# Optimization experiments

Measured on AMD Instinct MI355X. Metric: run time of the kernel, lower is better.

## Reference

```python
import jax
import jax.numpy as jnp
from jax import lax


D_MODEL = 4096
BATCH = 2
SEQ = 8192
DEPTH = 2

HEAD_DIM = 128
MIX_WIDTH = D_MODEL
A_HEADS = MIX_WIDTH // (2 * HEAD_DIM)
B_HEADS = MIX_WIDTH // (2 * HEAD_DIM)
A_WIDTH = A_HEADS * HEAD_DIM
B_WIDTH = B_HEADS * HEAD_DIM
HGRN_CHUNK = 64
SB_Q_BLOCK = 128
NSA_HEADS = MIX_WIDTH // HEAD_DIM
NSA_KV_HEADS = 4
NSA_GROUP = NSA_HEADS // NSA_KV_HEADS
KV_WIDTH = NSA_KV_HEADS * HEAD_DIM
CMP_LEN = 32
CMP_STRIDE = 16
SLC_LEN = 64
SLC_TOP = 16
WINDOW = 512
NSA_Q_BLOCK = 64
N_MEM = 256
XA_HEADS = 4
XA_WIDTH = XA_HEADS * HEAD_DIM
D_FF = ((8 * D_MODEL // 3 + 255) // 256) * 256
CONV_W = 3
ROPE_THETA = 10000.0
DN_ALPHA = (2 * DEPTH) ** 0.25
DN_BETA = (8 * DEPTH) ** -0.25
N_EVEN = (DEPTH + 1) // 2
N_ODD = DEPTH // 2
LN_EPS = 1e-5
RMS_EPS = 1e-6
NEG_INF = -1e30
FORCE_SCORE = 1e9


def layer_norm(x, g, b):
    xf = x.astype(jnp.float32)
    mu = jnp.mean(xf, axis=-1, keepdims=True)
    var = jnp.mean(jnp.square(xf - mu), axis=-1, keepdims=True)
    y = (xf - mu) * lax.rsqrt(var + LN_EPS) * g.astype(jnp.float32) + b.astype(jnp.float32)
    return y.astype(x.dtype)


def rope(t, pos):
    half = t.shape[-1] // 2
    inv_freq = ROPE_THETA ** (-jnp.arange(half, dtype=jnp.float32) / half)
    ang = pos.astype(jnp.float32)[:, None] * inv_freq[None, :]
    cos = jnp.cos(ang)[None, :, None, :]
    sin = jnp.sin(ang)[None, :, None, :]
    tf = t.astype(jnp.float32)
    t1, t2 = tf[..., :half], tf[..., half:]
    return jnp.concatenate([t1 * cos - t2 * sin, t2 * cos + t1 * sin], axis=-1).astype(t.dtype)


def masked_softmax(s, mask):
    s = jnp.where(mask, s, NEG_INF)
    return jnp.where(mask, jax.nn.softmax(s, axis=-1), 0.0)


def hgrn2_chunked(q, f_logit, i, lb):
    B, S, H, Dk = q.shape
    Dv = i.shape[-1]
    C = HGRN_CHUNK
    NC = S // C
    zf = f_logit.astype(jnp.float32)
    log_f = jnp.log(lb + (1.0 - lb) * jax.nn.sigmoid(zf))
    k = (1.0 - lb) * jax.nn.sigmoid(-zf)

    def chunks(t):
        return t.reshape(B, NC, C, H, t.shape[-1]).transpose(1, 0, 3, 2, 4)

    qc = chunks(q.astype(jnp.float32))
    kc = chunks(k)
    vc = chunks(i.astype(jnp.float32))
    bc = jnp.cumsum(chunks(log_f), axis=3)
    causal = jnp.tril(jnp.ones((C, C), dtype=bool))[:, :, None]

    def step(state, inp):
        q_, k_, v_, b_ = inp
        diff = b_[:, :, :, None, :] - b_[:, :, None, :, :]
        decay = jnp.exp(jnp.where(causal, diff, -jnp.inf))
        scores = jnp.einsum('bhtd,bhtsd->bhts', q_, decay * k_[:, :, None, :, :])
        o = jnp.einsum('bhts,bhsv->bhtv', scores, v_)
        o = o + jnp.einsum('bhtd,bhdv->bhtv', q_ * jnp.exp(b_), state)
        b_last = b_[:, :, -1, :]
        k_dec = k_ * jnp.exp(b_last[:, :, None, :] - b_)
        state = state * jnp.exp(b_last)[..., None] + jnp.einsum('bhsd,bhsv->bhdv', k_dec, v_)
        return state, o

    state0 = jnp.zeros((B, H, Dk, Dv), jnp.float32)
    _, o = lax.scan(step, state0, (qc, kc, vc, bc))
    return o.transpose(1, 0, 3, 2, 4).reshape(B, S, H, Dv)


def stick_breaking_attention(q, k, v):
    B, S, H, Dh = q.shape
    nb = S // SB_Q_BLOCK
    scale = Dh ** -0.5
    key_pos = jnp.arange(S)
    qb = q.reshape(B, nb, SB_Q_BLOCK, H, Dh).transpose(1, 0, 3, 2, 4)

    def block(args):
        q_blk, bi = args
        z = jnp.einsum('bhqd,bshd->bhqs', q_blk, k, preferred_element_type=jnp.float32) * scale
        t = bi * SB_Q_BLOCK + jnp.arange(SB_Q_BLOCK)
        mask = key_pos[None, :] < t[:, None]
        log_1m = jnp.where(mask, jax.nn.log_sigmoid(-z), 0.0)
        rev = lax.cumsum(log_1m, axis=3, reverse=True) - log_1m
        w = jnp.where(mask, jnp.exp(jax.nn.log_sigmoid(z) + rev), 0.0)
        return jnp.einsum('bhqs,bshd->bqhd', w.astype(v.dtype), v)

    out = lax.map(block, (qb, jnp.arange(nb)))
    return out.transpose(1, 0, 2, 3, 4).reshape(B, S, H, Dh)


def hgrn_stickbreak_mixer(h, w_in, lb, norm_w, w_out):
    B, S, _ = h.shape
    proj = h @ w_in
    cuts = [A_WIDTH, 2 * A_WIDTH, 3 * A_WIDTH, 4 * A_WIDTH, 4 * A_WIDTH + B_WIDTH, 4 * A_WIDTH + 2 * B_WIDTH]
    a_q, a_f, a_i, a_g, b_q, b_k, b_v = jnp.split(proj, cuts, axis=-1)

    def heads(t, n):
        return t.reshape(B, S, n, HEAD_DIM)

    o_a = hgrn2_chunked(heads(a_q, A_HEADS), heads(a_f, A_HEADS), heads(a_i, A_HEADS),
                        lb.reshape(A_HEADS, HEAD_DIM))
    gate = jax.nn.silu(heads(a_g, A_HEADS).astype(jnp.float32))
    o_a = o_a * lax.rsqrt(jnp.mean(jnp.square(o_a), axis=-1, keepdims=True) + RMS_EPS) \
        * norm_w.astype(jnp.float32) * gate
    o_b = stick_breaking_attention(heads(b_q, B_HEADS), heads(b_k, B_HEADS), heads(b_v, B_HEADS))
    o = jnp.concatenate([o_a.astype(h.dtype).reshape(B, S, A_WIDTH), o_b.reshape(B, S, B_WIDTH)], axis=-1)
    return o @ w_out


def compress_blocks(t, pos_emb, w1, w2, n_cmp):
    idx = jnp.arange(n_cmp)[:, None] * CMP_STRIDE + jnp.arange(CMP_LEN)[None, :]
    blocks = t[:, idx] + pos_emb[None, None, :, None, :]
    hid = jax.nn.gelu(jnp.einsum('bnlgd,lde->bnge', blocks, w1), approximate=False)
    return jnp.einsum('bnge,ef->bngf', hid, w2)


def nsa_mixer(h, w_in, cmp_pos, cmp_w1, cmp_w2, w_out, pos):
    B, S, _ = h.shape
    G, R, Dh = NSA_KV_HEADS, NSA_GROUP, HEAD_DIM
    scale = Dh ** -0.5
    proj = h @ w_in
    q_w = NSA_HEADS * Dh
    cuts = [q_w + j * KV_WIDTH for j in range(7)]
    q, kc, vc, ks, vs, kw, vw, gl = jnp.split(proj, cuts, axis=-1)
    q = q.reshape(B, S, NSA_HEADS, Dh)
    q_nope = q.reshape(B, S, G, R, Dh)
    q_rot = rope(q, pos).reshape(B, S, G, R, Dh)
    kc, vc, ks, vs, kw, vw = [t.reshape(B, S, G, Dh) for t in (kc, vc, ks, vs, kw, vw)]
    ks = rope(ks, pos)
    kw = rope(kw, pos)
    gates = jax.nn.sigmoid(gl.astype(jnp.float32)).reshape(B, S, G, R, 3)

    n_cmp = (S - CMP_LEN) // CMP_STRIDE + 1
    k_cmp = compress_blocks(kc, cmp_pos[0], cmp_w1[0], cmp_w2[0], n_cmp)
    v_cmp = compress_blocks(vc, cmp_pos[1], cmp_w1[1], cmp_w2[1], n_cmp)
    cmp_start = jnp.arange(n_cmp) * CMP_STRIDE
    cmp_end = cmp_start + CMP_LEN - 1
    n_slc = S // SLC_LEN
    n_top = min(SLC_TOP, n_slc)
    slc_start = jnp.arange(n_slc) * SLC_LEN
    overlap = ((cmp_start[:, None] < slc_start[None, :] + SLC_LEN)
               & (cmp_start[:, None] + CMP_LEN > slc_start[None, :])).astype(jnp.float32)
    k_blocks = ks.reshape(B, n_slc, SLC_LEN, G, Dh).transpose(0, 3, 1, 2, 4)
    v_blocks = vs.reshape(B, n_slc, SLC_LEN, G, Dh).transpose(0, 3, 1, 2, 4)
    b_ix = jnp.arange(B)[:, None, None, None]
    g_ix = jnp.arange(G)[None, :, None, None]
    kw_pad = jnp.pad(kw, ((0, 0), (WINDOW, 0), (0, 0), (0, 0)))
    vw_pad = jnp.pad(vw, ((0, 0), (WINDOW, 0), (0, 0), (0, 0)))
    QB = NSA_Q_BLOCK
    nb = S // QB

    def block(bi):
        q0 = bi * QB
        t = q0 + jnp.arange(QB)
        qr = lax.dynamic_slice_in_dim(q_rot, q0, QB, axis=1)
        qn = lax.dynamic_slice_in_dim(q_nope, q0, QB, axis=1)
        gt = lax.dynamic_slice_in_dim(gates, q0, QB, axis=1)
        s_c = jnp.einsum('bqgrd,bngd->bgrqn', qn, k_cmp, preferred_element_type=jnp.float32) * scale
        p_c = masked_softmax(s_c, cmp_end[None, :] <= t[:, None])
        o_c = jnp.einsum('bgrqn,bngd->bqgrd', p_c.astype(v_cmp.dtype), v_cmp)
        imp = jnp.einsum('bgrqn,nj->bgqj', p_c, overlap)
        cur = t // SLC_LEN
        j = jnp.arange(n_slc)
        forced = (j[None, :] == 0) | (j[None, :] == cur[:, None]) | (j[None, :] == cur[:, None] - 1)
        allowed = j[None, :] * SLC_LEN <= t[:, None]
        score = jnp.where(forced, FORCE_SCORE, jnp.where(allowed, imp, -1.0))
        _, idx = lax.top_k(score, n_top)
        k_sel = k_blocks[b_ix, g_ix, idx]
        v_sel = v_blocks[b_ix, g_ix, idx]
        tok = idx[..., None] * SLC_LEN + jnp.arange(SLC_LEN)
        smask = (tok <= t[None, None, :, None, None]).reshape(B, G, 1, QB, n_top * SLC_LEN)
        s_s = jnp.einsum('bqgrd,bgqkld->bgrqkl', qr, k_sel, preferred_element_type=jnp.float32) * scale
        p_s = masked_softmax(s_s.reshape(B, G, R, QB, n_top * SLC_LEN), smask)
        o_s = jnp.einsum('bgrqkl,bgqkld->bqgrd',
                         p_s.reshape(B, G, R, QB, n_top, SLC_LEN).astype(v_sel.dtype), v_sel)
        kwb = lax.dynamic_slice_in_dim(kw_pad, q0, QB + WINDOW, axis=1)
        vwb = lax.dynamic_slice_in_dim(vw_pad, q0, QB + WINDOW, axis=1)
        kp = q0 - WINDOW + jnp.arange(QB + WINDOW)
        wmask = (kp[None, :] >= 0) & (kp[None, :] <= t[:, None]) & (kp[None, :] > t[:, None] - WINDOW)
        s_w = jnp.einsum('bqgrd,bkgd->bgrqk', qr, kwb, preferred_element_type=jnp.float32) * scale
        p_w = masked_softmax(s_w, wmask)
        o_w = jnp.einsum('bgrqk,bkgd->bqgrd', p_w.astype(vwb.dtype), vwb)
        out = gt[..., 0:1] * o_c + gt[..., 1:2] * o_s + gt[..., 2:3] * o_w
        return out.astype(h.dtype)

    o = lax.map(block, jnp.arange(nb))
    o = o.transpose(1, 0, 2, 3, 4, 5).reshape(B, S, NSA_HEADS * Dh)
    return o @ w_out


def memory_cross_attention(h, mem, w_q, w_kv, w_o):
    B, S, _ = h.shape
    q = (h @ w_q).reshape(B, S, XA_HEADS, HEAD_DIM)
    kv = (mem @ w_kv).reshape(mem.shape[0], mem.shape[1], 2, XA_HEADS, HEAD_DIM)
    k, v = kv[:, :, 0], kv[:, :, 1]
    s = jnp.einsum('bshd,bmhd->bhsm', q, k, preferred_element_type=jnp.float32) * HEAD_DIM ** -0.5
    p = jax.nn.softmax(s, axis=-1)
    o = jnp.einsum('bhsm,bmhd->bshd', p.astype(v.dtype), v).reshape(B, S, XA_WIDTH)
    return o @ w_o


def conv_glu_ffn(h, w_up, conv_w, w_down):
    S = h.shape[1]
    a, u = jnp.split(h @ w_up, 2, axis=-1)
    a_pad = jnp.pad(a, ((0, 0), (CONV_W - 1, 0), (0, 0)))
    c = conv_w[CONV_W - 1] * a
    for tap in range(CONV_W - 1):
        c = c + conv_w[tap] * a_pad[:, tap:tap + S]
    return (jax.nn.gelu(c, approximate=False) * u) @ w_down


def setup_inputs(seed: int = 0) -> dict:
    key = jax.random.key(seed)
    ks = jax.random.split(key, 20)
    D = D_MODEL
    ab_in = 4 * A_WIDTH + 3 * B_WIDTH
    nsa_in = NSA_HEADS * HEAD_DIM + 6 * KV_WIDTH + 3 * NSA_HEADS

    def nrm(k, shape, s):
        return jax.random.normal(k, shape, jnp.float32) * s

    return {
        'x': nrm(ks[0], (BATCH, SEQ, D), 1.0),
        'mem': nrm(ks[1], (BATCH, N_MEM, D), 1.0),
        'ab_w_in': nrm(ks[2], (N_EVEN, D, ab_in), D ** -0.5),
        'hgrn_lb': nrm(ks[3], (N_EVEN + 1, A_WIDTH), 0.1),
        'hgrn_norm_w': 1.0 + nrm(ks[4], (N_EVEN, HEAD_DIM), 0.02),
        'ab_w_out': nrm(ks[5], (N_EVEN, A_WIDTH + B_WIDTH, D), DN_BETA * (A_WIDTH + B_WIDTH) ** -0.5),
        'nsa_w_in': nrm(ks[6], (N_ODD, D, nsa_in), D ** -0.5),
        'nsa_cmp_pos': nrm(ks[7], (N_ODD, 2, CMP_LEN, HEAD_DIM), 0.1),
        'nsa_cmp_w1': nrm(ks[8], (N_ODD, 2, CMP_LEN, HEAD_DIM, HEAD_DIM), (CMP_LEN * HEAD_DIM) ** -0.5),
        'nsa_cmp_w2': nrm(ks[9], (N_ODD, 2, HEAD_DIM, HEAD_DIM), HEAD_DIM ** -0.5),
        'nsa_w_out': nrm(ks[10], (N_ODD, NSA_HEADS * HEAD_DIM, D), DN_BETA * (NSA_HEADS * HEAD_DIM) ** -0.5),
        'xa_w_q': nrm(ks[11], (DEPTH, D, XA_WIDTH), D ** -0.5),
        'xa_w_kv': nrm(ks[12], (DEPTH, D, 2 * XA_WIDTH), D ** -0.5),
        'xa_w_o': nrm(ks[13], (DEPTH, XA_WIDTH, D), DN_BETA * XA_WIDTH ** -0.5),
        'ffn_w_up': nrm(ks[14], (DEPTH, D, 2 * D_FF), D ** -0.5),
        'ffn_conv': nrm(ks[15], (DEPTH, CONV_W, D_FF), CONV_W ** -0.5),
        'ffn_w_down': nrm(ks[16], (DEPTH, D_FF, D), DN_BETA * D_FF ** -0.5),
        'ln_g': 1.0 + nrm(ks[17], (DEPTH, 3, D), 0.02),
        'ln_b': nrm(ks[18], (DEPTH, 3, D), 0.02),
    }


def reference(x, mem, ab_w_in, hgrn_lb, hgrn_norm_w, ab_w_out, nsa_w_in, nsa_cmp_pos, nsa_cmp_w1,
              nsa_cmp_w2, nsa_w_out, xa_w_q, xa_w_kv, xa_w_o, ffn_w_up, ffn_conv, ffn_w_down, ln_g, ln_b):
    S = x.shape[1]
    pos = jnp.arange(S)
    lb_all = jnp.cumsum(jax.nn.softmax(hgrn_lb.astype(jnp.float32), axis=0), axis=0)
    h = x
    for layer in range(DEPTH):
        if layer % 2 == 0:
            e = layer // 2
            mix = hgrn_stickbreak_mixer(h, ab_w_in[e], lb_all[e], hgrn_norm_w[e], ab_w_out[e])
        else:
            o = layer // 2
            mix = nsa_mixer(h, nsa_w_in[o], nsa_cmp_pos[o], nsa_cmp_w1[o], nsa_cmp_w2[o], nsa_w_out[o], pos)
        h = layer_norm(DN_ALPHA * h + mix, ln_g[layer, 0], ln_b[layer, 0])
        h = layer_norm(DN_ALPHA * h + memory_cross_attention(h, mem, xa_w_q[layer], xa_w_kv[layer], xa_w_o[layer]),
                       ln_g[layer, 1], ln_b[layer, 1])
        h = layer_norm(DN_ALPHA * h + conv_glu_ffn(h, ffn_w_up[layer], ffn_conv[layer], ffn_w_down[layer]),
                       ln_g[layer, 2], ln_b[layer, 2])
    return h
```

## Files before the change

### kernel.hip

```cpp
#include <hip/hip_runtime.h>
#include <cstdio>
#include <cstdint>
namespace pg8 {
#define PG8_LAS __attribute__((address_space(3)))
typedef unsigned short bf16_t;
typedef short bf16x8 __attribute__((ext_vector_type(8)));
typedef float f32x4 __attribute__((ext_vector_type(4)));
typedef unsigned u32x4 __attribute__((ext_vector_type(4)));
constexpr int BM = 256, BK = 64, HALF = 128, HTB = HALF * BK * 2  , STAGE_BYTES = 8 * HTB, NXCD = 8, WGM = 8;

__host__ __device__ __forceinline__ int lds_byte(int r, int c) { const int st = (r >> 4) * 2 + (c >> 5), rr = r & 15, cc = c & 31, ob = rr * 64 + cc * 2; return st * 1024 + (ob ^ (((ob >> 9) & 1) << 5)); }
__host__ __device__ __forceinline__ void stage_rc(int b, int& R, int& C) { const int st = b / 1024, sb = b % 1024, swz = sb ^ (((sb >> 9) & 1) << 5); R = (st >> 1) * 16 + swz / 64; C = (st & 1) * 32 + (swz % 64) / 2; }
__host__ __device__ __forceinline__ int perm32(int rho) { const int n = rho >> 4, i = rho & 15; return 8 * (i >> 2) + 4 * n + (i & 3); }

struct Unit { int pm, pn; };
struct Gemm { const bf16_t* A; const bf16_t* Bt; int M, N, K; };

struct StaticOrder {
    int nM, nN, nwg, G, c;
    __host__ __device__ void init(int M, int N, int G_, int c_) { nM = M / BM; nN = N / BM; nwg = nM * nN; G = G_; c = c_; }
    __host__ __device__ bool next(int i, Unit& u) const {
        const long L = (long)i * G + c; if (L >= nwg) return false;
        int wgid = (int)L; { const int q = nwg / NXCD, r = nwg % NXCD, xcd = wgid % NXCD, off = wgid / NXCD; wgid = (xcd < r ? xcd * (q + 1) : r * (q + 1) + (xcd - r) * q) + off; }
        const int nig = WGM * nN, gid = wgid / nig, fm = gid * WGM, gsz = (nM - fm) < WGM ? (nM - fm) : WGM;
        u.pm = fm + ((wgid % nig) % gsz); u.pn = (wgid % nig) / gsz; return true;
    }
    __device__ __forceinline__ void a_ready(const Unit&) const {}
    __device__ __forceinline__ void done(const Unit&) const {}
};

__device__ __forceinline__ unsigned cvt_pk_bf16(float lo, float hi) { unsigned r; asm volatile("v_cvt_pk_bf16_f32 %0, %1, %2" : "=v"(r) : "v"(lo), "v"(hi)); return r; }
typedef float f32x2 __attribute__((ext_vector_type(2)));
__device__ __forceinline__ f32x2 gelu_pk(f32x2 v) {
    const f32x2 av = __builtin_elementwise_abs(v), d = av * 0.2316418882f + 1.0f;
    f32x2 t; t.x = __builtin_amdgcn_rcpf(d.x); t.y = __builtin_amdgcn_rcpf(d.y);
    f32x2 q = t * 0.5307027145f + (-0.7265760135f); q = q * t + 0.7107068705f; q = q * t + (-0.142248368f); q = q * t + 0.127414796f; q = q * t;
    const f32x2 s = (v * v) * (-0.72134752044f);
    f32x2 e; e.x = __builtin_amdgcn_exp2f(s.x); e.y = __builtin_amdgcn_exp2f(s.y);
    const f32x2 m = v * (q * e), r = v - m;
    f32x2 o; o.x = v.x < 0.f ? m.x : r.x; o.y = v.y < 0.f ? m.y : r.y; return o;
}

template <int ACT  > struct EpiBf16 {
    static constexpr bool PERM = true, AFTER_DRAIN = false; static_assert(ACT == 0 || ACT == 1, "EpiBf16: ACT is 0 (none) or 1 (gelu_pk)");
    bf16_t* O; int ldc; const float* bias; int split_cols; size_t split_stride; float scale0;
    __device__ __forceinline__ void operator()(const f32x4 (&acc)[2][2][4][2], const Unit& u, int wr, int wc, int fr, int fq) const {
        const int row0 = u.pm * BM + wr * 64 + fr; int colt = u.pn * BM; bf16_t* base = O;
        float sc = 1.f; if (split_cols) { const int t = colt / split_cols; base += (size_t)t * split_stride; colt -= t * split_cols; if (t == 0) sc = scale0; }
        const int col0 = colt + wc * 32 + 8 * fq, bcol0 = u.pn * BM + wc * 32 + 8 * fq;
        f32x4 bv[2][2];
#pragma unroll
        for (int bj = 0; bj < 2; ++bj)
#pragma unroll
            for (int n = 0; n < 2; ++n) bv[bj][n] = bias ? *(const f32x4*)(bias + bcol0 + bj * HALF + 4 * n) : (f32x4){0.f, 0.f, 0.f, 0.f};
#pragma unroll
        for (int ai = 0; ai < 2; ++ai)
#pragma unroll
            for (int m = 0; m < 4; ++m) { bf16_t* rowp = base + (size_t)(row0 + ai * HALF + m * 16) * ldc + col0;
#pragma unroll
                for (int bj = 0; bj < 2; ++bj) { f32x4 v0 = acc[ai][bj][m][0] + bv[bj][0], v1 = acc[ai][bj][m][1] + bv[bj][1];
                    if (ACT == 1) { f32x2 a = gelu_pk((f32x2){v0[0], v0[1]}), b = gelu_pk((f32x2){v0[2], v0[3]}), c = gelu_pk((f32x2){v1[0], v1[1]}), d = gelu_pk((f32x2){v1[2], v1[3]});
                        v0 = (f32x4){a.x, a.y, b.x, b.y}; v1 = (f32x4){c.x, c.y, d.x, d.y}; }
                    v0 = v0 * sc; v1 = v1 * sc; u32x4 w; w.x = cvt_pk_bf16(v0[0], v0[1]); w.y = cvt_pk_bf16(v0[2], v0[3]); w.z = cvt_pk_bf16(v1[0], v1[1]); w.w = cvt_pk_bf16(v1[2], v1[3]);
                    *(u32x4*)(rowp + bj * HALF) = w; } }
    }
};


struct EpiRes {
    static constexpr bool PERM = false, AFTER_DRAIN = false;
    float* Y; const float* res; int ldc; float alpha;
    __device__ __forceinline__ void operator()(const f32x4 (&acc)[2][2][4][2], const Unit& u, int wr, int wc, int fr, int fq) const {
        const int row0 = u.pm * BM + wr * 64 + fr, col0 = u.pn * BM + wc * 32 + 4 * fq;
#pragma unroll
        for (int ai = 0; ai < 2; ++ai)
#pragma unroll
            for (int m = 0; m < 4; ++m) { const size_t off = (size_t)(row0 + ai * HALF + m * 16) * ldc + col0;
#pragma unroll
                for (int bj = 0; bj < 2; ++bj)
#pragma unroll
                    for (int n = 0; n < 2; ++n) { const f32x4 r = *(const f32x4*)(res + off + bj * HALF + n * 16);
                        *(f32x4*)(Y + off + bj * HALF + n * 16) = r * alpha + acc[ai][bj][m][n]; } }
    }
};
struct RangeOrder {
    int nM, nN, ntot, c0, nw, c;
    __host__ __device__ void init(int M, int N, int c0_, int nw_, int c_) { nM = M / BM; nN = N / BM; ntot = nM * nN; c0 = c0_; nw = nw_; c = c_; }
    __host__ __device__ bool next(int i, Unit& u) const {
        if (c < c0 || c >= c0 + nw) return false;
        const int L = i * nw + (c - c0); if (L >= ntot) return false;
        u.pm = L / nN; u.pn = L % nN; return true;
    }
    __device__ __forceinline__ void a_ready(const Unit&) const {}
    __device__ __forceinline__ void done(const Unit&) const {}
};

struct ZeroOrder : StaticOrder {
    __host__ __device__ bool next(int i, Unit& u) const { const bool r = StaticOrder::next(i, u); u.pm = 0; u.pn = 0; return r; }
};

struct EpiResBf {
    static constexpr bool PERM = true, AFTER_DRAIN = false;
    bf16_t* Y; const bf16_t* res; int ldc; float alpha;
    __device__ __forceinline__ void operator()(const f32x4 (&acc)[2][2][4][2], const Unit& u, int wr, int wc, int fr, int fq) const {
        const int row0 = u.pm * BM + wr * 64 + fr, col0 = u.pn * BM + wc * 32 + 8 * fq;
#pragma unroll
        for (int ai = 0; ai < 2; ++ai)
#pragma unroll
            for (int m = 0; m < 4; ++m) { const size_t off = (size_t)(row0 + ai * HALF + m * 16) * ldc + col0;
#pragma unroll
                for (int bj = 0; bj < 2; ++bj) { const u32x4 r = *(const u32x4*)(res + off + bj * HALF);
                    const f32x4 v0 = acc[ai][bj][m][0], v1 = acc[ai][bj][m][1];
                    u32x4 w;
                    w.x = cvt_pk_bf16(__builtin_bit_cast(float, r.x << 16) * alpha + v0[0], __builtin_bit_cast(float, r.x & 0xffff0000u) * alpha + v0[1]);
                    w.y = cvt_pk_bf16(__builtin_bit_cast(float, r.y << 16) * alpha + v0[2], __builtin_bit_cast(float, r.y & 0xffff0000u) * alpha + v0[3]);
                    w.z = cvt_pk_bf16(__builtin_bit_cast(float, r.z << 16) * alpha + v1[0], __builtin_bit_cast(float, r.z & 0xffff0000u) * alpha + v1[1]);
                    w.w = cvt_pk_bf16(__builtin_bit_cast(float, r.w << 16) * alpha + v1[2], __builtin_bit_cast(float, r.w & 0xffff0000u) * alpha + v1[3]);
                    *(u32x4*)(Y + off + bj * HALF) = w; } }
    }
};

struct EpiResF {
    static constexpr bool PERM = true, AFTER_DRAIN = false;
    float* Y; const bf16_t* res; int ldc; float alpha;
    __device__ __forceinline__ void operator()(const f32x4 (&acc)[2][2][4][2], const Unit& u, int wr, int wc, int fr, int fq) const {
        const int row0 = u.pm * BM + wr * 64 + fr, col0 = u.pn * BM + wc * 32 + 8 * fq;
#pragma unroll
        for (int ai = 0; ai < 2; ++ai)
#pragma unroll
            for (int m = 0; m < 4; ++m) { const size_t off = (size_t)(row0 + ai * HALF + m * 16) * ldc + col0;
#pragma unroll
                for (int bj = 0; bj < 2; ++bj) { const u32x4 r = *(const u32x4*)(res + off + bj * HALF);
                    f32x4 o0, o1;
                    o0[0] = __builtin_bit_cast(float, r.x << 16); o0[1] = __builtin_bit_cast(float, r.x & 0xffff0000u); o0[2] = __builtin_bit_cast(float, r.y << 16); o0[3] = __builtin_bit_cast(float, r.y & 0xffff0000u);
                    o1[0] = __builtin_bit_cast(float, r.z << 16); o1[1] = __builtin_bit_cast(float, r.z & 0xffff0000u); o1[2] = __builtin_bit_cast(float, r.w << 16); o1[3] = __builtin_bit_cast(float, r.w & 0xffff0000u);
                    *(f32x4*)(Y + off + bj * HALF) = o0 * alpha + acc[ai][bj][m][0]; *(f32x4*)(Y + off + bj * HALF + 4) = o1 * alpha + acc[ai][bj][m][1]; } }
    }
};

struct EpiResLn {
    static constexpr bool PERM = true, AFTER_DRAIN = false;
    bf16_t* Y; const float* stats; const float* g; const float* b; int ldc; float alpha;
    __device__ __forceinline__ void operator()(const f32x4 (&acc)[2][2][4][2], const Unit& u, int wr, int wc, int fr, int fq) const {
        const int row0 = u.pm * BM + wr * 64 + fr, col0 = u.pn * BM + wc * 32 + 8 * fq;
        f32x4 gv[2][2], bv[2][2];
#pragma unroll
        for (int bj = 0; bj < 2; ++bj)
#pragma unroll
            for (int n = 0; n < 2; ++n) { gv[bj][n] = *(const f32x4*)(g + col0 + bj * HALF + 4 * n) * alpha; bv[bj][n] = *(const f32x4*)(b + col0 + bj * HALF + 4 * n) * alpha; }
#pragma unroll
        for (int ai = 0; ai < 2; ++ai)
#pragma unroll
            for (int m = 0; m < 4; ++m) { const int row = row0 + ai * HALF + m * 16; const size_t off = (size_t)row * ldc + col0;
                const float mean = stats[2 * row], rstd = stats[2 * row + 1];
#pragma unroll
                for (int bj = 0; bj < 2; ++bj) { const u32x4 r = *(const u32x4*)(Y + off + bj * HALF);
                    f32x4 y0, y1;
                    y0[0] = __builtin_bit_cast(float, r.x << 16); y0[1] = __builtin_bit_cast(float, r.x & 0xffff0000u); y0[2] = __builtin_bit_cast(float, r.y << 16); y0[3] = __builtin_bit_cast(float, r.y & 0xffff0000u);
                    y1[0] = __builtin_bit_cast(float, r.z << 16); y1[1] = __builtin_bit_cast(float, r.z & 0xffff0000u); y1[2] = __builtin_bit_cast(float, r.w << 16); y1[3] = __builtin_bit_cast(float, r.w & 0xffff0000u);
                    const f32x4 o0 = (y0 - mean) * rstd * gv[bj][0] + bv[bj][0] + acc[ai][bj][m][0], o1 = (y1 - mean) * rstd * gv[bj][1] + bv[bj][1] + acc[ai][bj][m][1];
                    u32x4 w; w.x = cvt_pk_bf16(o0[0], o0[1]); w.y = cvt_pk_bf16(o0[2], o0[3]); w.z = cvt_pk_bf16(o1[0], o1[1]); w.w = cvt_pk_bf16(o1[2], o1[3]);
                    *(u32x4*)(Y + off + bj * HALF) = w; } }
    }
};
template <class Epi, class Sched, bool ALIGN_EPI = false, bool SP2 = false>
__device__ __forceinline__ void gemm_phase(PG8_LAS unsigned char* lds, const Gemm g, const Sched& S, const Epi& E) {
    int tid_l = threadIdx.x; asm volatile("" : "+v"(tid_l)); const int tid = tid_l, wid = __builtin_amdgcn_readfirstlane(tid >> 6), lane = tid & 63, wr = wid >> 2, wc = wid & 3, fr = lane & 15, fq = lane >> 4;
    const int K = g.K, nt = K / BK;
    unsigned voffA[2], voffB[2];
#pragma unroll
    for (int i = 0; i < 2; ++i) { int R, C; stage_rc(tid * 16 + i * 8192, R, C); const int Rb = Epi::PERM ? ((R & ~31) + perm32(R & 31)) : R;
        voffA[i] = (unsigned)(R * K + C) * 2u; voffB[i] = (unsigned)(Rb * K + C) * 2u; }
    const size_t kstep = (size_t)(BK * 2);
    const size_t hstep = (size_t)HALF * K * 2;
    const size_t tstep = 2 * hstep;
    const unsigned ldsw = (unsigned)wid * 1024u;
    const int aoff = lds_byte(wr * 64 + fr, fq * 8), boff = lds_byte(wc * 32 + fr, fq * 8);
#define PG8_SA(b, h) (((b) * 2 + (h)) * HTB)
#define PG8_SB(b, h) ((4 + (b) * 2 + (h)) * HTB)
#define PG8_STAGE(bufoff, gbase, voff) do { _Pragma("unroll") for (int _i = 0; _i < 2; ++_i) \
        __builtin_amdgcn_global_load_lds((const unsigned*)((const char*)(gbase) + (voff)[_i]), (PG8_LAS unsigned*)(lds + (bufoff) + ldsw + _i * 8192), 16, 0, 0); } while (0)
#define PG8_LDA(dst, b, h) do { _Pragma("unroll") for (int m = 0; m < 4; ++m) _Pragma("unroll") for (int k = 0; k < 2; ++k) dst[m][k] = *(const PG8_LAS bf16x8*)(lds + PG8_SA(b, h) + aoff + m * 2048 + k * 1024); } while (0)
#define PG8_LDB(dst, b, h) do { _Pragma("unroll") for (int n = 0; n < 2; ++n) _Pragma("unroll") for (int k = 0; k < 2; ++k) dst[n][k] = *(const PG8_LAS bf16x8*)(lds + PG8_SB(b, h) + boff + n * 2048 + k * 1024); } while (0)
#define PG8_MMA(ai, bj, At, Bt) do { __builtin_amdgcn_s_setprio(1); _Pragma("unroll") for (int m = 0; m < 4; ++m) _Pragma("unroll") for (int n = 0; n < 2; ++n) _Pragma("unroll") for (int k = 0; k < 2; ++k) \
        acc[ai][bj][m][n] = __builtin_amdgcn_mfma_f32_16x16x32_bf16(Bt[n][k], At[m][k], acc[ai][bj][m][n], 0, 0, 0); __builtin_amdgcn_s_setprio(0); } while (0)
#define PG8_WAIT_V(n) asm volatile("s_waitcnt vmcnt(" #n ")" ::: "memory")
#define PG8_WAIT_L(n) asm volatile("s_waitcnt lgkmcnt(" #n ")" ::: "memory")
#define PG8_BAR __builtin_amdgcn_s_barrier()
#define PG8_SCHED __builtin_amdgcn_sched_barrier(0)
    Unit cur, nxt; int ui = 0;
    if (!S.next(0, cur)) return;
    f32x4 acc[2][2][4][2];
#pragma unroll
    for (int a = 0; a < 2; ++a)
#pragma unroll
        for (int b = 0; b < 2; ++b)
#pragma unroll
            for (int m = 0; m < 4; ++m)
#pragma unroll
                for (int n = 0; n < 2; ++n) acc[a][b][m][n] = (f32x4){0.f, 0.f, 0.f, 0.f};
    bf16x8 At[4][2], B0[2][2], B1[2][2];
    const char* cA = (const char*)g.A + (size_t)cur.pm * tstep; const char* cB = (const char*)g.Bt + (size_t)cur.pn * tstep;
    S.a_ready(cur);
    if constexpr (SP2) {
        PG8_STAGE(PG8_SB(0, 0), cB, voffB); PG8_STAGE(PG8_SB(0, 1), cB + hstep, voffB); PG8_STAGE(PG8_SA(0, 0), cA, voffA); PG8_STAGE(PG8_SA(0, 1), cA + hstep, voffA);
        if (wr == 1) PG8_BAR;
        PG8_WAIT_V(2); PG8_BAR;
        PG8_STAGE(PG8_SB(1, 0), cB + kstep, voffB); PG8_STAGE(PG8_SA(1, 0), cA + kstep, voffA); PG8_STAGE(PG8_SB(1, 1), cB + hstep + kstep, voffB);
        PG8_WAIT_V(6); PG8_BAR;
    } else {
        PG8_STAGE(PG8_SB(0, 0), cB, voffB); PG8_STAGE(PG8_SA(0, 0), cA, voffA); PG8_STAGE(PG8_SB(0, 1), cB + hstep, voffB); PG8_STAGE(PG8_SA(0, 1), cA + hstep, voffA);
        if (wr == 1) PG8_BAR;
        PG8_WAIT_V(4); PG8_BAR;
        PG8_STAGE(PG8_SB(1, 0), cB + kstep, voffB); PG8_STAGE(PG8_SA(1, 0), cA + kstep, voffA); PG8_STAGE(PG8_SB(1, 1), cB + hstep + kstep, voffB);
        PG8_WAIT_V(6); PG8_BAR;
    }
    for (;;) {
        const bool has_next = S.next(ui + 1, nxt);
        const char* nA = has_next ? (const char*)g.A + (size_t)nxt.pm * tstep : cA; const char* nB = has_next ? (const char*)g.Bt + (size_t)nxt.pn * tstep : cB;
        for (int t = 0; t < nt; t += 2) {
            const bool last = (t == nt - 2);
            const char* a1 = cA + (size_t)(t + 1) * kstep;
            const char* a2 = last ? nA : cA + (size_t)(t + 2) * kstep; const char* b2 = last ? nB : cB + (size_t)(t + 2) * kstep;
            const char* a3 = a2 + kstep; const char* b3 = b2 + kstep;
            if (last && has_next) S.a_ready(nxt);
            if constexpr (SP2) {
            PG8_LDB(B0, 0, 0); PG8_LDB(B1, 0, 1); PG8_SCHED; PG8_LDA(At, 0, 0); PG8_STAGE(PG8_SA(1, 1), a1 + hstep, voffA);
            PG8_WAIT_V(8); PG8_WAIT_L(0); PG8_BAR; PG8_MMA(0, 0, At, B0); PG8_MMA(0, 1, At, B1); PG8_BAR; PG8_SCHED;
            PG8_LDA(At, 0, 1); PG8_STAGE(PG8_SB(0, 0), b2, voffB); PG8_STAGE(PG8_SB(0, 1), b2 + hstep, voffB); PG8_STAGE(PG8_SA(0, 0), a2, voffA);
            PG8_WAIT_V(8); PG8_WAIT_L(0); PG8_BAR; PG8_MMA(1, 0, At, B0); PG8_MMA(1, 1, At, B1); PG8_BAR; PG8_SCHED;
            PG8_LDB(B0, 1, 0); PG8_LDB(B1, 1, 1); PG8_SCHED; PG8_LDA(At, 1, 0); PG8_STAGE(PG8_SA(0, 1), a2 + hstep, voffA);
            PG8_WAIT_V(8); PG8_WAIT_L(0); PG8_BAR; PG8_MMA(0, 0, At, B0); PG8_MMA(0, 1, At, B1); PG8_BAR; PG8_SCHED;
            PG8_LDA(At, 1, 1); PG8_STAGE(PG8_SB(1, 0), b3, voffB); PG8_STAGE(PG8_SB(1, 1), b3 + hstep, voffB); PG8_STAGE(PG8_SA(1, 0), a3, voffA);
            PG8_WAIT_V(8); PG8_WAIT_L(0); PG8_BAR; PG8_MMA(1, 0, At, B0); PG8_MMA(1, 1, At, B1); PG8_BAR; PG8_SCHED;
            } else {
            PG8_LDB(B0, 0, 0); PG8_SCHED; PG8_LDA(At, 0, 0); PG8_STAGE(PG8_SA(1, 1), a1 + hstep, voffA);
            PG8_WAIT_L(8); PG8_BAR; PG8_WAIT_L(0); PG8_MMA(0, 0, At, B0); PG8_BAR; PG8_SCHED;
            PG8_LDB(B1, 0, 1); PG8_STAGE(PG8_SB(0, 0), b2, voffB);
            PG8_BAR; PG8_WAIT_L(0); PG8_MMA(0, 1, At, B1); PG8_BAR;
            PG8_LDA(At, 0, 1); PG8_STAGE(PG8_SA(0, 0), a2, voffA);
            PG8_BAR; PG8_WAIT_L(0); PG8_MMA(1, 0, At, B0); PG8_BAR; PG8_SCHED;
            PG8_STAGE(PG8_SB(0, 1), b2 + hstep, voffB);
            PG8_WAIT_V(6); PG8_BAR; PG8_MMA(1, 1, At, B1); PG8_BAR;
            PG8_LDB(B0, 1, 0); PG8_SCHED; PG8_LDA(At, 1, 0); PG8_STAGE(PG8_SA(0, 1), a2 + hstep, voffA);
            PG8_WAIT_L(8); PG8_BAR; PG8_WAIT_L(0); PG8_MMA(0, 0, At, B0); PG8_BAR; PG8_SCHED;
            PG8_LDB(B1, 1, 1); PG8_STAGE(PG8_SB(1, 0), b3, voffB);
            PG8_BAR; PG8_WAIT_L(0); PG8_MMA(0, 1, At, B1); PG8_BAR;
            PG8_LDA(At, 1, 1); PG8_STAGE(PG8_SA(1, 0), a3, voffA);
            PG8_BAR; PG8_WAIT_L(0); PG8_MMA(1, 0, At, B0); PG8_BAR; PG8_SCHED;
            PG8_STAGE(PG8_SB(1, 1), b3 + hstep, voffB);
            PG8_WAIT_V(6); PG8_BAR; PG8_MMA(1, 1, At, B1); PG8_BAR;
            }
        }
        if constexpr (ALIGN_EPI) { if (wr == 0) PG8_BAR; }
        if constexpr (!Epi::AFTER_DRAIN) { E(acc, cur, wr, wc, fr, fq); S.done(cur); }
        if (!has_next) break;
#pragma unroll
        for (int a = 0; a < 2; ++a)
#pragma unroll
            for (int b = 0; b < 2; ++b)
#pragma unroll
                for (int m = 0; m < 4; ++m)
#pragma unroll
                    for (int n = 0; n < 2; ++n) acc[a][b][m][n] = (f32x4){0.f, 0.f, 0.f, 0.f};
        cur = nxt; cA = nA; cB = nB; ++ui;
        if constexpr (ALIGN_EPI) { if (wr == 1) PG8_BAR; }
    }
    PG8_WAIT_V(0);
    if constexpr (!ALIGN_EPI) { if (wr == 0) PG8_BAR; }
    PG8_BAR;
    if constexpr (Epi::AFTER_DRAIN) { E.fused(acc, cur, wr, wc, fr, fq, lds, wid, lane); S.done(cur); }
#undef PG8_SA
#undef PG8_SB
#undef PG8_STAGE
#undef PG8_LDA
#undef PG8_LDB
#undef PG8_MMA
#undef PG8_WAIT_V
#undef PG8_WAIT_L
#undef PG8_BAR
#undef PG8_SCHED
}
}

#ifndef PG8_SP2
#define PG8_SP2 true
#endif
#ifndef PG8_ALIGN
#define PG8_ALIGN true
#endif
constexpr int NWAVES = 8, NTHR = 512;
constexpr int BATCH = 2, SEQ = 8192, DM = 4096, MTOK = BATCH * SEQ;
constexpr int HD = 128;
constexpr int A_HEADS = 16, B_HEADS = 16, A_W = 2048, B_W = 2048, AB_IN = 4 * A_W + 3 * B_W;
constexpr int NSA_H = 32, NSA_G = 4, NSA_R = 8, KVW = 512, NSA_IN = 4096 + 6 * KVW + 96, NSA_INP = 7424;
constexpr int NCMP = 511, NCMPP = 512, NSLC = 128, NTOP = 16, WINDOW = 512;
constexpr int NMEM = 256, XH = 4, XW = 512;
constexpr int DFF = 11008, DFF2 = 22016;
constexpr float LN_EPS = 1e-5f, RMS_EPS = 1e-6f;
constexpr float DN_ALPHA = 1.41421356237309515f;
constexpr size_t MiB = (size_t)1 << 20;
constexpr size_t WS_CTL = 0, CTL_ZERO_BYTES = 1 * MiB;
constexpr size_t WS_W_ABIN = 1 * MiB;
constexpr size_t WS_W_ABOUT = WS_W_ABIN + 112 * MiB;
constexpr size_t WS_W_NSAIN = WS_W_ABOUT + 32 * MiB;
constexpr size_t WS_W_NSAOUT = WS_W_NSAIN + 58 * MiB;
constexpr size_t WS_W_XQ = WS_W_NSAOUT + 32 * MiB;
constexpr size_t WS_W_XKV = WS_W_XQ + 8 * MiB;
constexpr size_t WS_W_XO = WS_W_XKV + 16 * MiB;
constexpr size_t WS_W_UP = WS_W_XO + 8 * MiB;
constexpr size_t WS_W_DOWN = WS_W_UP + 344 * MiB;
constexpr size_t WS_W_C1 = WS_W_DOWN + 172 * MiB;
constexpr size_t WS_W_C2 = WS_W_C1 + 2 * MiB;
constexpr size_t WS_MEMB = WS_W_C2 + 1 * MiB;
constexpr size_t WS_HB = WS_MEMB + 4 * MiB;
constexpr size_t WS_Y = WS_HB + 128 * MiB;
constexpr size_t WS_BIG = WS_Y + 256 * MiB;
constexpr size_t WS_G = WS_BIG + 688 * MiB;
constexpr size_t WS_O = WS_G + 344 * MiB;
constexpr size_t WS_MISC = WS_O + 128 * MiB;
constexpr size_t WS_END = WS_MISC + 64 * MiB;
constexpr size_t WS_XQ = WS_MISC;
constexpr size_t WS_XO = WS_MISC + 16 * MiB;
constexpr size_t WS_XKV = WS_MISC + 32 * MiB;
constexpr size_t WS_LB = WS_MISC + 34 * MiB;
constexpr size_t WS_ROPE = WS_MISC + 36 * MiB;
constexpr size_t WS_STATS = WS_MISC + 35 * MiB;
constexpr size_t WS_PROJ0 = WS_BIG;
constexpr size_t WS_SPREV = WS_BIG + 448 * MiB;
constexpr size_t WS_QT = WS_G;
constexpr size_t WS_OINTRA = WS_G + 64 * MiB;
constexpr size_t WS_DEC = WS_G + 192 * MiB;
constexpr size_t WS_DS = WS_Y;
constexpr size_t WS_PROJ1 = WS_BIG;
constexpr size_t WS_QROT = WS_BIG + 232 * MiB;
constexpr size_t WS_KSROT = WS_BIG + 360 * MiB;
constexpr size_t WS_KWROT = WS_BIG + 376 * MiB;
constexpr size_t WS_KCMP = WS_BIG + 392 * MiB;
constexpr size_t WS_VCMP = WS_BIG + 393 * MiB;
constexpr size_t WS_OVL = WS_BIG + 394 * MiB;
constexpr size_t WS_SEL = WS_BIG + 395 * MiB;
constexpr size_t WS_IMP = WS_G + 256 * MiB;
constexpr size_t WS_O32 = WS_G;
static_assert(WS_SPREV + 128 * MiB <= WS_G && WS_DEC + 2 * MiB <= WS_O && WS_SEL + MiB <= WS_G, "ws map");
constexpr int CW_TMO = 0, CW_CODE = 1;
constexpr int CW_BAR = 4096;
constexpr int RING_OFF = 0, RING_BYTES = 131072;
constexpr int LDSCTL_OFF = RING_BYTES, MISC_OFF = LDSCTL_OFF + 320;
constexpr int LDS_BYTES = 147456;
static_assert(MISC_OFF + 128 <= LDS_BYTES, "LDS map");

#define GAS __attribute__((address_space(1)))
#define LAS __attribute__((address_space(3)))
typedef unsigned short bf16;
typedef unsigned v4u __attribute__((ext_vector_type(4)));
typedef unsigned v2u __attribute__((ext_vector_type(2)));
typedef float f32x4 __attribute__((ext_vector_type(4)));
typedef float f32x2 __attribute__((ext_vector_type(2)));
typedef float f32x16 __attribute__((ext_vector_type(16)));
typedef short bf16x8 __attribute__((ext_vector_type(8)));
typedef short s16x4 __attribute__((ext_vector_type(4)));
typedef GAS unsigned gu32;
#define RLX_AGENT __ATOMIC_RELAXED, __HIP_MEMORY_SCOPE_AGENT
#define LDS_WAIT() asm volatile("s_waitcnt lgkmcnt(0)" ::: "memory")
#define VM_WAIT() asm volatile("s_waitcnt vmcnt(0)" ::: "memory")
#define SBAR() __builtin_amdgcn_sched_barrier(0)
__device__ __forceinline__ unsigned f2bf(float f) { unsigned u = __builtin_bit_cast(unsigned, f); return (u + 0x7fffu + ((u >> 16) & 1u)) >> 16; }
__device__ __forceinline__ unsigned pk2(float lo, float hi) { return f2bf(lo) | (f2bf(hi) << 16); }
__device__ __forceinline__ float bf2f(unsigned short b) { return __builtin_bit_cast(float, (unsigned)b << 16); }
__device__ __forceinline__ float bflo(unsigned w) { return __builtin_bit_cast(float, w << 16); }
__device__ __forceinline__ float bfhi(unsigned w) { return __builtin_bit_cast(float, w & 0xffff0000u); }
__device__ __forceinline__ unsigned cvtpk(float lo, float hi) { unsigned r; asm volatile("v_cvt_pk_bf16_f32 %0, %1, %2" : "=v"(r) : "v"(lo), "v"(hi)); return r; }
__device__ __forceinline__ float wave_sum(float v) {
#pragma unroll
    for (int o = 1; o < 64; o <<= 1) v += __shfl_xor(v, o);
    return v;
}
__device__ __forceinline__ float sigmoidf_(float x) { return __builtin_amdgcn_rcpf(1.f + __builtin_amdgcn_exp2f(-1.4426950408889634f * x)); }
__device__ __forceinline__ float gelu1(float v) { pg8::f32x2 r = pg8::gelu_pk((pg8::f32x2){v, 0.f}); return r.x; }
#define XB_TMO      128
#define XB_XCNT(j)  (256  + 64 * (j))
#define XB_XSUB(j)  (1280 + 64 * (j))
#define XB_XGEN(j)  (2304 + 64 * (j))
#define XB_TOP      3328
#define XB_TOPGEN   3392
#define XCD_BAR_WORDS 3456
#define XB_SPIN_CAP (1u << 18)
#define LAS __attribute__((address_space(3)))

__device__ __forceinline__ unsigned xb_ld(unsigned* p)              { return __hip_atomic_load(p, __ATOMIC_RELAXED, __HIP_MEMORY_SCOPE_AGENT); }
__device__ __forceinline__ unsigned xb_add(unsigned* p, unsigned v) { return __hip_atomic_fetch_add(p, v, __ATOMIC_RELAXED, __HIP_MEMORY_SCOPE_AGENT); }
__device__ __forceinline__ unsigned xb_xcc_id() { return (unsigned)__builtin_amdgcn_s_getreg((3 << 11) | 20) & 0xFu; }
#define XB_SPIN(cond, bar) do { unsigned _sp = 0; while (cond) { __builtin_amdgcn_s_sleep(1); \
    if ((++_sp & 255u) == 0u) { if (xb_ld(&(bar)[XB_TMO])) break; if (_sp > XB_SPIN_CAP) { atomicAdd(&(bar)[XB_TMO], 1u); break; } } } } while (0)

struct XcdBarrier {
    unsigned* bar; unsigned x;
    volatile LAS unsigned* st;
};

__device__ __forceinline__ XcdBarrier xcd_barrier_post(unsigned* bar, volatile LAS unsigned* st) {
    XcdBarrier b; b.bar = bar; b.x = xb_xcc_id(); b.st = st;
    if (threadIdx.x == 0) (void)xb_add(&bar[XB_XCNT(b.x)], 1u);
    return b;
}
__device__ __forceinline__ void xcd_barrier_complete(unsigned* bar, unsigned x, unsigned& nloc, unsigned& nx) {
    const unsigned G = gridDim.x * gridDim.y * gridDim.z;
    unsigned sum, cnt, mine, sp = 0u;
    for (;;) {
        sum = 0u; cnt = 0u; mine = 0u;
#pragma unroll
        for (unsigned j = 0; j < 16; ++j) { const unsigned c = xb_ld(&bar[XB_XCNT(j)]); sum += c; cnt += (c > 0u) ? 1u : 0u; mine = (j == x) ? c : mine; }
        if (sum == G) break;
        __builtin_amdgcn_s_sleep(1);
        if ((++sp & 255u) == 0u) { if (xb_ld(&bar[XB_TMO])) break; if (sp > XB_SPIN_CAP) { atomicAdd(&bar[XB_TMO], 1u); break; } }
    }
    nloc = mine > 0u ? mine : 1u; nx = cnt > 0u ? cnt : 1u;
}

__device__ __forceinline__ void xcd_barrier(const XcdBarrier& b) {
    asm volatile("s_waitcnt vmcnt(0)" ::: "memory");
    __syncthreads();
    if (threadIdx.x == 0) {
        unsigned* bar = b.bar;
        __builtin_amdgcn_s_waitcnt(0);
        unsigned nloc = b.st[0], nx = b.st[1];
        if (nloc == 0u) { xcd_barrier_complete(bar, b.x, nloc, nx); b.st[0] = nloc; b.st[1] = nx; }
        const unsigned old = xb_add(&bar[XB_XSUB(b.x)], 1u);
        const unsigned gen = old / nloc;
        if (old + 1u == (gen + 1u) * nloc) {
            __builtin_amdgcn_fence(__ATOMIC_RELEASE, "agent");
            asm volatile("s_waitcnt vmcnt(0)" ::: "memory");
            const unsigned og = xb_add(&bar[XB_TOP], 1u);
            const unsigned tg = og / nx;
            if (og + 1u == (tg + 1u) * nx) xb_add(&bar[XB_TOPGEN], 1u);
            else XB_SPIN(xb_ld(&bar[XB_TOPGEN]) == tg, bar);
            __builtin_amdgcn_fence(__ATOMIC_ACQUIRE, "agent");
            xb_add(&bar[XB_XGEN(b.x)], 1u);
            asm volatile("s_waitcnt vmcnt(0)" ::: "memory");
        } else {
            XB_SPIN(xb_ld(&bar[XB_XGEN(b.x)]) == gen, bar);
            __builtin_amdgcn_fence(__ATOMIC_ACQUIRE, "agent");
            asm volatile("s_waitcnt vmcnt(0)" ::: "memory");
        }
    }
    __syncthreads();
}


constexpr int ATT_D = 128, KVBLK = 64;
constexpr int SHM_V = KVBLK * ATT_D * 2, SHM_K = KVBLK * ATT_D * 2;
constexpr int ATT_K_OFF = 0, ATT_V_OFF = SHM_K, ATT_BUF = SHM_K + SHM_V, ATT_WS_OFF = 2 * ATT_BUF;
constexpr int ATT_X_OFF = ATT_WS_OFF + NWAVES * 256;
#define KSWZ(row, colB) ((row) * 256 + ((colB) ^ (((row) & 7) << 4)))
__device__ __forceinline__ int crow(int r, int hi) { return (r & 3) + 8 * (r >> 2) + 4 * hi; }
__device__ __forceinline__ int v_st(int k, int c) { const int kk = (k & ~0xC) | ((k & 4) << 1) | ((k & 8) >> 1); return ((kk >> 3) * 4 + (c >> 5)) * 512 + ((kk & 7) * 32 + (c & 31)) * 2; }
__device__ __forceinline__ int v_rd_base(int lane) { return ((lane & 3) << 3) | (((lane >> 2) & 3) << 6) | (((lane >> 4) & 1) << 5) | (((lane >> 5) & 1) << 8); }
constexpr int v_rd_off(int d0, int ks, int half) { return d0 * 512 + ks * 4096 + half * 2048; }
template <int OFF> __device__ __forceinline__ s16x4 tr_read(int vb) {
  s16x4 r; asm volatile("ds_read_b64_tr_b16 %0, %1 offset:%2" : "=&v"(r) : "v"(vb), "i"(OFF) : "memory"); return r;
}
__device__ __forceinline__ void qkt(f32x16& p0, f32x16& p1, const LAS char* Ks, const bf16x8* qr, int r32, int hi) {
  p0 = f32x16{}; p1 = f32x16{};
#pragma unroll
  for (int d0 = 0; d0 < 8; ++d0) { const int cb = (d0 * 16 + hi * 8) * 2;
    const bf16x8 b0 = *(const LAS bf16x8*)(Ks + KSWZ(r32, cb));
    const bf16x8 b1 = *(const LAS bf16x8*)(Ks + KSWZ(32 + r32, cb));
    p0 = __builtin_amdgcn_mfma_f32_32x32x16_bf16(b0, qr[d0], p0, 0, 0, 0);
    p1 = __builtin_amdgcn_mfma_f32_32x32x16_bf16(b1, qr[d0], p1, 0, 0, 0); }
}
__device__ __forceinline__ void pack_p(const f32x16& p0, const f32x16& p1, bf16x8& pa0, bf16x8& pa1, bf16x8& pa2, bf16x8& pa3) {
#define PK4(P, BASE, OUT) do { unsigned a0 = cvtpk(P[BASE + 0], P[BASE + 1]), a1 = cvtpk(P[BASE + 2], P[BASE + 3]);   \
    unsigned b0 = cvtpk(P[BASE + 4], P[BASE + 5]), b1 = cvtpk(P[BASE + 6], P[BASE + 7]);                              \
    auto r0 = __builtin_amdgcn_permlane32_swap(a0, b0, false, false); auto r1 = __builtin_amdgcn_permlane32_swap(a1, b1, false, false); \
    v4u w = {r0[0], r1[0], r0[1], r1[1]}; OUT = __builtin_bit_cast(bf16x8, w); } while (0)
  PK4(p0, 0, pa0); PK4(p0, 8, pa1); PK4(p1, 0, pa2); PK4(p1, 8, pa3);
#undef PK4
}
template <int D0> __device__ __forceinline__ void pv_one(f32x16& od, int vb, bf16x8 pa0, bf16x8 pa1, bf16x8 pa2, bf16x8 pa3) {
  const s16x4 l0 = tr_read<v_rd_off(D0, 0, 0)>(vb), h0 = tr_read<v_rd_off(D0, 0, 1)>(vb), l1 = tr_read<v_rd_off(D0, 1, 0)>(vb), h1 = tr_read<v_rd_off(D0, 1, 1)>(vb);
  const s16x4 l2 = tr_read<v_rd_off(D0, 2, 0)>(vb), h2 = tr_read<v_rd_off(D0, 2, 1)>(vb), l3 = tr_read<v_rd_off(D0, 3, 0)>(vb), h3 = tr_read<v_rd_off(D0, 3, 1)>(vb);
  asm volatile("s_waitcnt lgkmcnt(0)" ::: "memory"); SBAR();
#define PKV(L, H) (bf16x8){L[0], L[1], L[2], L[3], H[0], H[1], H[2], H[3]}
  od = __builtin_amdgcn_mfma_f32_32x32x16_bf16(pa0, PKV(l0, h0), od, 0, 0, 0);
  od = __builtin_amdgcn_mfma_f32_32x32x16_bf16(pa1, PKV(l1, h1), od, 0, 0, 0);
  od = __builtin_amdgcn_mfma_f32_32x32x16_bf16(pa2, PKV(l2, h2), od, 0, 0, 0);
  od = __builtin_amdgcn_mfma_f32_32x32x16_bf16(pa3, PKV(l3, h3), od, 0, 0, 0);
#undef PKV
}
__device__ __forceinline__ void pv_d0(f32x16* o, int vb, bf16x8 pa0, bf16x8 pa1, bf16x8 pa2, bf16x8 pa3) {
  pv_one<0>(o[0], vb, pa0, pa1, pa2, pa3); pv_one<1>(o[1], vb, pa0, pa1, pa2, pa3); pv_one<2>(o[2], vb, pa0, pa1, pa2, pa3); pv_one<3>(o[3], vb, pa0, pa1, pa2, pa3);
}
struct KVStage { bf16x8 ks0, ks1, vs0, vs1; };
__device__ __forceinline__ void kv_load(KVStage& s, const bf16* Kh, const bf16* Vh, long ldk, long ldv, int k0, int sr, int sc) {
  s.ks0 = *(const bf16x8*)(Kh + (long)(k0 + sr) * ldk + sc); s.ks1 = *(const bf16x8*)(Kh + (long)(k0 + 32 + sr) * ldk + sc);
  s.vs0 = *(const bf16x8*)(Vh + (long)(k0 + sr) * ldv + sc); s.vs1 = *(const bf16x8*)(Vh + (long)(k0 + 32 + sr) * ldv + sc);
}
__device__ __forceinline__ void kv_write(const KVStage& s, LAS char* lds, int sr, int sc) {
  *(LAS bf16x8*)(lds + ATT_V_OFF + v_st(sr, sc)) = s.vs0; *(LAS bf16x8*)(lds + ATT_V_OFF + v_st(32 + sr, sc)) = s.vs1;
  *(LAS bf16x8*)(lds + ATT_K_OFF + KSWZ(sr, sc * 2)) = s.ks0; *(LAS bf16x8*)(lds + ATT_K_OFF + KSWZ(32 + sr, sc * 2)) = s.ks1;
}
struct KVDma { int ko[2], vo[2]; };
__device__ __forceinline__ void kv_dma_init(KVDma& d, int ldk, int ldv, int wid, int lane) {
#pragma unroll
  for (int i = 0; i < 2; ++i) { const int p = wid * 2 + i;
    const int row = p * 4 + (lane >> 4), cp = lane & 15; d.ko[i] = row * ldk + ((cp ^ (row & 7)) << 3);
    const int sub = p * 2 + (lane >> 5), kk = (sub >> 2) * 8 + ((lane & 31) >> 2), k = (kk & ~0xC) | ((kk & 4) << 1) | ((kk & 8) >> 1), c = (sub & 3) * 32 + (lane & 3) * 8;
    d.vo[i] = k * ldv + c; }
}
__device__ __forceinline__ void kv_dma(const KVDma& d, const bf16* Kt, const bf16* Vt, LAS char* lds, int buf, int wid) {
#pragma unroll
  for (int i = 0; i < 2; ++i) {
    __builtin_amdgcn_global_load_lds((const unsigned*)(Kt + d.ko[i]), (LAS unsigned*)(lds + buf + ATT_K_OFF + (wid * 2 + i) * 1024), 16, 0, 0);
    __builtin_amdgcn_global_load_lds((const unsigned*)(Vt + d.vo[i]), (LAS unsigned*)(lds + buf + ATT_V_OFF + (wid * 2 + i) * 1024), 16, 0, 0); }
}
__device__ __forceinline__ void rescale_o(f32x16* o, float a, LAS float* al_l, int r32, int hi) {
  if (__any(a < 1.f)) { if (hi == 0) al_l[r32] = a; LDS_WAIT();
#pragma unroll
    for (int r = 0; r < 16; ++r) { const float f = al_l[crow(r, hi)];
#pragma unroll
      for (int d = 0; d < 4; ++d) o[d][r] *= f; }
    LDS_WAIT(); }
}
constexpr float ATT_SCALE = 0.088388347648318440f, ATT_C = ATT_SCALE * 1.4426950408889634f, ATT_THR = 8.f;
__device__ __forceinline__ void softmax_tile(f32x16& p0, f32x16& p1, float& m_reg, float& l_reg, float& alpha) {
  float pmax = p0[0];
#pragma unroll
  for (int r = 1; r < 16; ++r) pmax = fmaxf(pmax, p0[r]);
#pragma unroll
  for (int r = 0; r < 16; ++r) pmax = fmaxf(pmax, p1[r]);
  { auto rr = __builtin_amdgcn_permlane32_swap(__float_as_uint(pmax), __float_as_uint(pmax), false, false);
    pmax = fmaxf(__uint_as_float(rr[0]), __uint_as_float(rr[1])); }
  float mn;
  if (__all(pmax - m_reg <= ATT_THR / ATT_SCALE)) { mn = m_reg; alpha = 1.f; }
  else { mn = fmaxf(m_reg, pmax); alpha = __builtin_amdgcn_exp2f((m_reg - mn) * ATT_C); m_reg = mn; }
  const float mnC = -mn * ATT_C;
#pragma unroll
  for (int r = 0; r < 16; ++r) { p0[r] = __builtin_amdgcn_exp2f(fmaf(p0[r], ATT_C, mnC)); p1[r] = __builtin_amdgcn_exp2f(fmaf(p1[r], ATT_C, mnC)); }
  float ps = 0.f;
#pragma unroll
  for (int r = 0; r < 16; ++r) ps += p0[r] + p1[r];
  { auto rr = __builtin_amdgcn_permlane32_swap(__float_as_uint(ps), __float_as_uint(ps), false, false);
    ps = __uint_as_float(rr[0]) + __uint_as_float(rr[1]); }
  l_reg = l_reg * alpha + ps;
}
__device__ __forceinline__ void load_q(bf16x8* qr, const bf16* Qw) {
#pragma unroll
  for (int d0 = 0; d0 < 8; ++d0) qr[d0] = *(const bf16x8*)(Qw + d0 * 16);
}

struct Frame {
    LAS unsigned char* lds;
    unsigned char* ws;
    int tid, lane, wave, G, bid;
    __device__ __forceinline__ void fresh() { int t = threadIdx.x; asm volatile("" : "+v"(t)); tid = t; lane = t & 63; wave = __builtin_amdgcn_readfirstlane(t >> 6);
        int g_ = gridDim.x, b_ = blockIdx.x; asm volatile("" : "+s"(g_), "+s"(b_)); G = g_; bid = b_; }
};
struct Args { const float* in[19]; float* out; unsigned char* ws; int ph_lo, ph_hi; };
enum { IN_X = 0, IN_MEM, IN_AB_W_IN, IN_HGRN_LB, IN_HGRN_NW, IN_AB_W_OUT, IN_NSA_W_IN, IN_NSA_CMP_POS, IN_NSA_CMP_W1, IN_NSA_CMP_W2, IN_NSA_W_OUT,
       IN_XA_WQ, IN_XA_WKV, IN_XA_WO, IN_FFN_UP, IN_FFN_CONV, IN_FFN_DOWN, IN_LN_G, IN_LN_B };

__device__ __forceinline__ void p0_transpose_item(const float* W, int K, int N, bf16* WT, LAS float* scr, int item, int lane) {
    const int nblk = N / 32, kb = item / nblk, nb = item % nblk, k0 = 64 * kb, n0 = 32 * nb;
#pragma unroll 8
    for (int i = 0; i < 32; ++i) { const int kk = 2 * i + (lane >> 5); scr[kk * 33 + (lane & 31)] = W[(size_t)(k0 + kk) * N + n0 + (lane & 31)]; }
    LDS_WAIT(); asm volatile("" ::: "memory");
    const int c = lane & 7;
#pragma unroll
    for (int j = 0; j < 4; ++j) { const int n = (lane >> 3) + 8 * j; const LAS float* s = scr + (8 * c) * 33 + n;
        v4u o; o.x = pk2(s[0 * 33], s[1 * 33]); o.y = pk2(s[2 * 33], s[3 * 33]); o.z = pk2(s[4 * 33], s[5 * 33]); o.w = pk2(s[6 * 33], s[7 * 33]);
        *(GAS v4u*)(WT + (size_t)(n0 + n) * K + k0 + 8 * c) = o; }
    LDS_WAIT(); asm volatile("" ::: "memory");
}
__device__ __forceinline__ void transpose_mat(Frame& F, const float* W, int K, int N, bf16* WT) {
    LAS float* scr = (LAS float*)(F.lds + RING_OFF + F.wave * 16384);
    const int gw = F.bid * NWAVES + F.wave, NGW = F.G * NWAVES;
    const int nitems = (K / 64) * (N / 32);
    for (int it = gw; it < nitems; it += NGW) p0_transpose_item(W, K, N, WT, scr, it, F.lane);
}
__device__ __forceinline__ void cvt_flat(Frame& F, const float* src, bf16* dst, long n8) {
    for (long i = (long)F.bid * NTHR + F.tid; i < n8; i += (long)F.G * NTHR) {
        const f32x4 a = *(const f32x4*)(src + i * 8), b = *(const f32x4*)(src + i * 8 + 4);
        v4u o; o.x = pk2(a.x, a.y); o.y = pk2(a.z, a.w); o.z = pk2(b.x, b.y); o.w = pk2(b.z, b.w);
        *(v4u*)(dst + i * 8) = o; }
}
__device__ __forceinline__ void p0_prologue(Frame& F, const Args& A) {
    unsigned char* ws = F.ws;
    transpose_mat(F, A.in[IN_AB_W_IN], DM, AB_IN, (bf16*)(ws + WS_W_ABIN));
    transpose_mat(F, A.in[IN_AB_W_OUT], DM, DM, (bf16*)(ws + WS_W_ABOUT));
    transpose_mat(F, A.in[IN_NSA_W_IN], DM, NSA_IN, (bf16*)(ws + WS_W_NSAIN));
    transpose_mat(F, A.in[IN_NSA_W_OUT], DM, DM, (bf16*)(ws + WS_W_NSAOUT));
    for (int l = 0; l < 2; ++l) {
        transpose_mat(F, A.in[IN_XA_WQ] + (size_t)l * DM * XW, DM, XW, (bf16*)(ws + WS_W_XQ) + (size_t)l * XW * DM);
        transpose_mat(F, A.in[IN_XA_WKV] + (size_t)l * DM * 2 * XW, DM, 2 * XW, (bf16*)(ws + WS_W_XKV) + (size_t)l * 2 * XW * DM);
        transpose_mat(F, A.in[IN_XA_WO] + (size_t)l * XW * DM, XW, DM, (bf16*)(ws + WS_W_XO) + (size_t)l * DM * XW);
        transpose_mat(F, A.in[IN_FFN_UP] + (size_t)l * DM * DFF2, DM, DFF2, (bf16*)(ws + WS_W_UP) + (size_t)l * DFF2 * DM);
        transpose_mat(F, A.in[IN_FFN_DOWN] + (size_t)l * DFF * DM, DFF, DM, (bf16*)(ws + WS_W_DOWN) + (size_t)l * DM * DFF);
        transpose_mat(F, A.in[IN_NSA_CMP_W1] + (size_t)l * 32 * HD * HD, 32 * HD, HD, (bf16*)(ws + WS_W_C1) + (size_t)l * HD * 32 * HD);
        transpose_mat(F, A.in[IN_NSA_CMP_W2] + (size_t)l * HD * HD, HD, HD, (bf16*)(ws + WS_W_C2) + (size_t)l * HD * HD);
    }
    cvt_flat(F, A.in[IN_X], (bf16*)(ws + WS_HB), (long)MTOK * DM / 8);
    cvt_flat(F, A.in[IN_MEM], (bf16*)(ws + WS_MEMB), (long)BATCH * NMEM * DM / 8);
    { v4u z = {0u, 0u, 0u, 0u}; v4u* p = (v4u*)((bf16*)(ws + WS_W_NSAIN) + (size_t)NSA_IN * DM); const long n = (long)(NSA_INP - NSA_IN) * DM / 8;
      for (long i = (long)F.bid * NTHR + F.tid; i < n; i += (long)F.G * NTHR) p[i] = z; }
    { float* tab = (float*)(ws + WS_ROPE);
      for (int i = F.bid * NTHR + F.tid; i < SEQ * 64; i += F.G * NTHR) { const int t = i >> 6, d = i & 63;
          float sn, cs; sincosf((float)t * powf(10000.0f, -(float)d * (1.0f / 64.0f)), &sn, &cs); tab[(size_t)t * 128 + d] = cs; tab[(size_t)t * 128 + 64 + d] = sn; } }
    { const float* lbp = A.in[IN_HGRN_LB]; float* lbo = (float*)(ws + WS_LB);
      for (int i = F.bid * NTHR + F.tid; i < A_W; i += F.G * NTHR) { const float a = lbp[i], b = lbp[A_W + i], m = fmaxf(a, b), ea = __expf(a - m), eb = __expf(b - m); lbo[i] = ea / (ea + eb); } }
}

__device__ __forceinline__ void ln_phase(Frame& F, const bf16* Y, const float* g, const float* b, float* h32, bf16* hb, float* stats) {
    const int gw = F.bid * NWAVES + F.wave, NGW = F.G * NWAVES;
    for (int m = gw; m < MTOK; m += NGW) {
        const v4u* yr = (const v4u*)(Y + (size_t)m * DM) + F.lane;
        float v[8][8]; float s = 0.f;
#pragma unroll
        for (int j = 0; j < 8; ++j) { const v4u x = yr[64 * j];
            v[j][0] = bflo(x.x); v[j][1] = bfhi(x.x); v[j][2] = bflo(x.y); v[j][3] = bfhi(x.y); v[j][4] = bflo(x.z); v[j][5] = bfhi(x.z); v[j][6] = bflo(x.w); v[j][7] = bfhi(x.w);
#pragma unroll
            for (int q = 0; q < 8; ++q) s += v[j][q]; }
        const float mean = wave_sum(s) * (1.f / DM); float s2 = 0.f;
#pragma unroll
        for (int j = 0; j < 8; ++j)
#pragma unroll
            for (int q = 0; q < 8; ++q) { v[j][q] -= mean; s2 += v[j][q] * v[j][q]; }
        const float rstd = 1.f / sqrtf(wave_sum(s2) * (1.f / DM) + LN_EPS);
        if (F.lane == 0) { stats[2 * m] = mean; stats[2 * m + 1] = rstd; }
#pragma unroll
        for (int j = 0; j < 8; ++j) { const int c0 = 8 * F.lane + 512 * j;
            const f32x4 g0 = *(const f32x4*)(g + c0), g1 = *(const f32x4*)(g + c0 + 4), b0 = *(const f32x4*)(b + c0), b1 = *(const f32x4*)(b + c0 + 4);
            f32x4 r0, r1;
            r0.x = v[j][0] * rstd * g0.x + b0.x; r0.y = v[j][1] * rstd * g0.y + b0.y; r0.z = v[j][2] * rstd * g0.z + b0.z; r0.w = v[j][3] * rstd * g0.w + b0.w;
            r1.x = v[j][4] * rstd * g1.x + b1.x; r1.y = v[j][5] * rstd * g1.y + b1.y; r1.z = v[j][6] * rstd * g1.z + b1.z; r1.w = v[j][7] * rstd * g1.w + b1.w;
            if (h32) { *(f32x4*)(h32 + (size_t)m * DM + c0) = r0; *(f32x4*)(h32 + (size_t)m * DM + c0 + 4) = r1; }
            v4u w; w.x = pk2(r0.x, r0.y); w.y = pk2(r0.z, r0.w); w.z = pk2(r1.x, r1.y); w.w = pk2(r1.z, r1.w);
            *(v4u*)(hb + (size_t)m * DM + c0) = w; }
    }
}

__device__ __forceinline__ void convglu_phase(Frame& F, const bf16* UP, const float* cw, bf16* Gm) {
    constexpr int NCG = DFF / 8, RB = 16, NRB = MTOK / RB;
    const long nitems = (long)NCG * NRB;
    for (long it = (long)F.bid * NTHR + F.tid; it < nitems; it += (long)F.G * NTHR) {
        const int cg = (int)(it % NCG), rb = (int)(it / NCG), c0 = cg * 8, t0 = rb * RB;
        float w0[8], w1[8], w2[8];
#pragma unroll
        for (int j = 0; j < 8; ++j) { w0[j] = cw[c0 + j]; w1[j] = cw[DFF + c0 + j]; w2[j] = cw[2 * DFF + c0 + j]; }
        float am2[8], am1[8];
        if ((t0 & (SEQ - 1)) == 0) {
#pragma unroll
            for (int j = 0; j < 8; ++j) { am2[j] = 0.f; am1[j] = 0.f; }
        } else {
            const v4u x2 = *(const v4u*)(UP + (size_t)(t0 - 2) * DFF2 + c0), x1 = *(const v4u*)(UP + (size_t)(t0 - 1) * DFF2 + c0);
            am2[0] = bflo(x2.x); am2[1] = bfhi(x2.x); am2[2] = bflo(x2.y); am2[3] = bfhi(x2.y); am2[4] = bflo(x2.z); am2[5] = bfhi(x2.z); am2[6] = bflo(x2.w); am2[7] = bfhi(x2.w);
            am1[0] = bflo(x1.x); am1[1] = bfhi(x1.x); am1[2] = bflo(x1.y); am1[3] = bfhi(x1.y); am1[4] = bflo(x1.z); am1[5] = bfhi(x1.z); am1[6] = bflo(x1.w); am1[7] = bfhi(x1.w);
        }
#pragma unroll 4
        for (int r = 0; r < RB; ++r) {
            const size_t row = (size_t)(t0 + r);
            const v4u xa = *(const v4u*)(UP + row * DFF2 + c0), xu = *(const v4u*)(UP + row * DFF2 + DFF + c0);
            float a[8], u[8];
            a[0] = bflo(xa.x); a[1] = bfhi(xa.x); a[2] = bflo(xa.y); a[3] = bfhi(xa.y); a[4] = bflo(xa.z); a[5] = bfhi(xa.z); a[6] = bflo(xa.w); a[7] = bfhi(xa.w);
            u[0] = bflo(xu.x); u[1] = bfhi(xu.x); u[2] = bflo(xu.y); u[3] = bfhi(xu.y); u[4] = bflo(xu.z); u[5] = bfhi(xu.z); u[6] = bflo(xu.w); u[7] = bfhi(xu.w);
            float o[8];
#pragma unroll
            for (int j = 0; j < 8; j += 2) {
                const float c0v = w2[j] * a[j] + w1[j] * am1[j] + w0[j] * am2[j], c1v = w2[j + 1] * a[j + 1] + w1[j + 1] * am1[j + 1] + w0[j + 1] * am2[j + 1];
                const pg8::f32x2 gg = pg8::gelu_pk((pg8::f32x2){c0v, c1v}); o[j] = gg.x * u[j]; o[j + 1] = gg.y * u[j + 1]; }
            v4u w; w.x = pk2(o[0], o[1]); w.y = pk2(o[2], o[3]); w.z = pk2(o[4], o[5]); w.w = pk2(o[6], o[7]);
            *(v4u*)(Gm + row * DFF + c0) = w;
#pragma unroll
            for (int j = 0; j < 8; ++j) { am2[j] = am1[j]; am1[j] = a[j]; }
        }
    }
}

__device__ __forceinline__ void xattn_phase(Frame& F, const bf16* XQ, const bf16* XKV, bf16* XO) {
    const int tid = F.tid, wid = F.wave, lane = F.lane, r32 = lane & 31, hi = lane >> 5;
    LAS char* lds = (LAS char*)F.lds;
    LAS float* wsc = (LAS float*)(lds + ATT_WS_OFF + wid * 256);
    const int vb0 = (int)(uintptr_t)(lds + ATT_V_OFF) + v_rd_base(lane);
    KVDma dm; kv_dma_init(dm, 2 * XW, 2 * XW, wid, lane);
    constexpr int NU = (MTOK / 256) * XH;
    for (int u = F.bid; u < NU; u += F.G) {
        const int head = u % XH, rbk = u / XH, row0 = rbk * 256, b = row0 / SEQ;
        const bf16* Kh = XKV + (size_t)b * NMEM * 2 * XW + head * HD; const bf16* Vh = Kh + XW;
        bf16x8 qr[8]; load_q(qr, XQ + (size_t)(row0 + wid * 32 + r32) * XW + head * HD + hi * 8);
        float m_reg = -1e30f, l_reg = 0.f; f32x16 o[4] = {};
        __syncthreads();
        kv_dma(dm, Kh, Vh, lds, 0, wid);
        for (int j = 0; j < NMEM / KVBLK; ++j) {
            const int buf = (j & 1) * ATT_BUF;
            VM_WAIT(); __syncthreads();
            if (j + 1 < NMEM / KVBLK) kv_dma(dm, Kh + (size_t)(j + 1) * KVBLK * 2 * XW, Vh + (size_t)(j + 1) * KVBLK * 2 * XW, lds, ATT_BUF - buf, wid);
            f32x16 p0, p1; qkt(p0, p1, lds + buf + ATT_K_OFF, qr, r32, hi);
            float alpha; softmax_tile(p0, p1, m_reg, l_reg, alpha);
            rescale_o(o, alpha, wsc, r32, hi);
            bf16x8 pa0, pa1, pa2, pa3; pack_p(p0, p1, pa0, pa1, pa2, pa3);
            pv_d0(o, vb0 + buf, pa0, pa1, pa2, pa3);
        }
        if (hi == 0) wsc[32 + r32] = l_reg; LDS_WAIT();
        bf16* Ow = XO + (size_t)(row0 + wid * 32) * XW + head * HD;
#pragma unroll
        for (int r = 0; r < 16; ++r) { const int orow = crow(r, hi); const float rl = __builtin_amdgcn_rcpf(wsc[32 + orow]);
#pragma unroll
            for (int d0 = 0; d0 < 4; ++d0) Ow[(size_t)orow * XW + d0 * 32 + r32] = (bf16)f2bf(o[d0][r] * rl); }
        LDS_WAIT();
    }
}

template <int K>
__device__ __forceinline__ f32x4 mma_tile(const LAS char* A, int lda, const LAS char* B, int ldb, int fr, int fq) {
    f32x4 acc = {0.f, 0.f, 0.f, 0.f};
#pragma unroll
    for (int k0 = 0; k0 < K; k0 += 32) {
        const bf16x8 a = *(const LAS bf16x8*)(A + fr * lda + (k0 + 8 * fq) * 2);
        const bf16x8 b = *(const LAS bf16x8*)(B + fr * ldb + (k0 + 8 * fq) * 2);
        acc = __builtin_amdgcn_mfma_f32_16x16x32_bf16(a, b, acc, 0, 0, 0);
    }
    return acc;
}
constexpr int HG_CH = 64, HG_NC = SEQ / HG_CH, HG_ITEMS = BATCH * A_HEADS * HG_NC;
constexpr int HG_QT = 0, HG_KT = 17408, HG_KH = 34816, HG_VT = 53248, HG_PT = 71680, HG_SEG = 80896;
constexpr int HG_SP = 17408, HG_OT = 52224;
__device__ __forceinline__ void hgrn_phase_a(Frame& F, const bf16* P0, const float* lbv, bf16* QTg, float* OINTRA, float* DS, float* DEC) {
    LAS char* lds = (LAS char*)F.lds;
    const int tid = F.tid, wid = F.wave, lane = F.lane, fr = lane & 15, fq = lane >> 4;
    const int d = tid & 127, sq = tid >> 7;
    for (int it = F.bid; it < HG_ITEMS; it += F.G) {
        const int c = it % HG_NC, bh = it / HG_NC, h = bh % A_HEADS, b = bh / A_HEADS;
        const size_t row0 = (size_t)b * SEQ + (size_t)c * HG_CH;
        const float lb = lbv[h * HD + d], omlb = 1.f - lb;
        float cum[16], kk[16];
        { float run = 0.f;
#pragma unroll
          for (int j = 0; j < 16; ++j) { const float z = bf2f(P0[(row0 + 16 * sq + j) * AB_IN + A_W + h * HD + d]); const float sg = sigmoidf_(z);
              run += __logf(lb + omlb * sg); cum[j] = run; kk[j] = omlb * (1.f - sg); }
          ((LAS float*)(lds + HG_SEG))[sq * 128 + d] = run; }
        LDS_WAIT(); __syncthreads();
        float base = 0.f, total = 0.f;
#pragma unroll
        for (int q = 0; q < 4; ++q) { const float sgm = ((LAS float*)(lds + HG_SEG))[q * 128 + d]; total += sgm; if (q < sq) base += sgm; }
        unsigned kh[8], vt[8];
#pragma unroll
        for (int j = 0; j < 16; j += 2) {
            float e[2][3]; unsigned short vr[2];
#pragma unroll
            for (int jj = 0; jj < 2; ++jj) { const int s = 16 * sq + j + jj; const float bb = base + cum[j + jj];
                const float q = bf2f(P0[(row0 + s) * AB_IN + h * HD + d]); vr[jj] = P0[(row0 + s) * AB_IN + 2 * A_W + h * HD + d];
                const float qt = q * __expf(bb), kt = kk[j + jj] * __expf(-bb), kht = kk[j + jj] * __expf(total - bb);
                const unsigned short qb16 = (unsigned short)f2bf(qt);
                *(LAS unsigned short*)(lds + HG_QT + s * 272 + d * 2) = qb16; QTg[(row0 + s) * A_W + h * HD + d] = qb16;
                *(LAS unsigned short*)(lds + HG_KT + s * 272 + d * 2) = (unsigned short)f2bf(kt);
                e[jj][0] = kht; }
            kh[j >> 1] = pk2(e[0][0], e[1][0]); vt[j >> 1] = (unsigned)vr[0] | ((unsigned)vr[1] << 16);
        }
        { LAS v4u* pk = (LAS v4u*)(lds + HG_KH + d * 144 + sq * 32); pk[0] = (v4u){kh[0], kh[1], kh[2], kh[3]}; pk[1] = (v4u){kh[4], kh[5], kh[6], kh[7]};
          LAS v4u* pv = (LAS v4u*)(lds + HG_VT + d * 144 + sq * 32); pv[0] = (v4u){vt[0], vt[1], vt[2], vt[3]}; pv[1] = (v4u){vt[4], vt[5], vt[6], vt[7]}; }
        if (sq == 3) DEC[(size_t)it * HD + d] = __expf(total);
        LDS_WAIT(); __syncthreads();
#pragma unroll
        for (int k = 0; k < 2; ++k) { const int tau = 2 * wid + k, ti = tau >> 2, si = tau & 3;
            f32x4 acc = {0.f, 0.f, 0.f, 0.f};
            if (si <= ti) acc = mma_tile<128>(lds + HG_QT + ti * 16 * 272, 272, lds + HG_KT + si * 16 * 272, 272, fr, fq);
#pragma unroll
            for (int i = 0; i < 4; ++i) { const int t = 16 * ti + 4 * fq + i, s = 16 * si + fr; const float v = (s <= t) ? acc[i] : 0.f;
                *(LAS unsigned short*)(lds + HG_PT + t * 144 + s * 2) = (unsigned short)f2bf(v); } }
        LDS_WAIT(); __syncthreads();
#pragma unroll
        for (int k = 0; k < 4; ++k) { const int tau = wid + 8 * k, ti = tau >> 3, vi = tau & 7;
            const f32x4 acc = mma_tile<64>(lds + HG_PT + ti * 16 * 144, 144, lds + HG_VT + vi * 16 * 144, 144, fr, fq);
#pragma unroll
            for (int i = 0; i < 4; ++i) OINTRA[(row0 + 16 * ti + 4 * fq + i) * A_W + h * HD + 16 * vi + fr] = acc[i]; }
#pragma unroll
        for (int k = 0; k < 8; ++k) { const int tau = wid + 8 * k, vi = tau >> 3, ki = tau & 7;
            const f32x4 acc = mma_tile<64>(lds + HG_VT + vi * 16 * 144, 144, lds + HG_KH + ki * 16 * 144, 144, fr, fq);
#pragma unroll
            for (int i = 0; i < 4; ++i) DS[((size_t)it * HD + 16 * vi + 4 * fq + i) * HD + 16 * ki + fr] = acc[i]; }
        LDS_WAIT(); __syncthreads();
    }
}
__device__ __forceinline__ void hgrn_phase_b(Frame& F, const float* DS, const float* DEC, bf16* SPREV) {
    const int tid = F.tid, dvl = tid >> 5, dk4 = (tid & 31) * 4;
    for (int item = F.bid; item < BATCH * A_HEADS * 8; item += F.G) {
        const int sl = item & 7, bh = item >> 3, dv = sl * 16 + dvl;
        f32x4 S = {0.f, 0.f, 0.f, 0.f};
        for (int c0 = 0; c0 < HG_NC; c0 += 8) {
            f32x4 ds[8], dc[8];
#pragma unroll
            for (int k = 0; k < 8; ++k) { const size_t it = (size_t)bh * HG_NC + c0 + k; ds[k] = *(const f32x4*)(DS + (it * HD + dv) * HD + dk4); dc[k] = *(const f32x4*)(DEC + it * HD + dk4); }
#pragma unroll
            for (int k = 0; k < 8; ++k) { const size_t it = (size_t)bh * HG_NC + c0 + k;
                v2u w; w.x = pk2(S.x, S.y); w.y = pk2(S.z, S.w); *(v2u*)(SPREV + (it * HD + dv) * HD + dk4) = w;
                S = S * dc[k] + ds[k]; }
        }
    }
}
__device__ __forceinline__ void hgrn_phase_c(Frame& F, const bf16* P0, const bf16* QTg, const float* OINTRA, const bf16* SPREV, const float* nw, bf16* Ob) {
    LAS char* lds = (LAS char*)F.lds;
    const int tid = F.tid, wid = F.wave, lane = F.lane, fr = lane & 15, fq = lane >> 4;
    for (int it = F.bid; it < HG_ITEMS; it += F.G) {
        const int c = it % HG_NC, bh = it / HG_NC, h = bh % A_HEADS, b = bh / A_HEADS;
        const size_t row0 = (size_t)b * SEQ + (size_t)c * HG_CH;
        { const int s = tid >> 3, ch = (tid & 7) * 16; const bf16* src = QTg + (row0 + s) * A_W + h * HD + ch;
          const v4u x0 = *(const v4u*)src, x1 = *(const v4u*)(src + 8); LAS v4u* dst = (LAS v4u*)(lds + HG_QT + s * 272 + ch * 2); dst[0] = x0; dst[1] = x1; }
        { const int dv = tid >> 2, ch = (tid & 3) * 32; const bf16* src = SPREV + ((size_t)it * HD + dv) * HD + ch;
          const v4u x0 = *(const v4u*)src, x1 = *(const v4u*)(src + 8), x2 = *(const v4u*)(src + 16), x3 = *(const v4u*)(src + 24);
          LAS v4u* dst = (LAS v4u*)(lds + HG_SP + dv * 272 + ch * 2); dst[0] = x0; dst[1] = x1; dst[2] = x2; dst[3] = x3; }
        LDS_WAIT(); __syncthreads();
#pragma unroll
        for (int k = 0; k < 4; ++k) { const int tau = wid + 8 * k, ti = tau >> 3, vi = tau & 7;
            const f32x4 acc = mma_tile<128>(lds + HG_QT + ti * 16 * 272, 272, lds + HG_SP + vi * 16 * 272, 272, fr, fq);
#pragma unroll
            for (int i = 0; i < 4; ++i) { const int t = 16 * ti + 4 * fq + i, dv = 16 * vi + fr;
                *(LAS float*)(lds + HG_OT + (t * 132 + dv) * 4) = acc[i] + OINTRA[(row0 + t) * A_W + h * HD + dv]; } }
        LDS_WAIT(); __syncthreads();
#pragma unroll
        for (int k = 0; k < 8; ++k) { const int t = wid * 8 + k;
            const float v0 = *(LAS float*)(lds + HG_OT + (t * 132 + lane) * 4), v1 = *(LAS float*)(lds + HG_OT + (t * 132 + 64 + lane) * 4);
            const float ss = wave_sum(v0 * v0 + v1 * v1); const float r = 1.f / sqrtf(ss * (1.f / HD) + RMS_EPS);
            const float g0 = bf2f(P0[(row0 + t) * AB_IN + 3 * A_W + h * HD + lane]), g1 = bf2f(P0[(row0 + t) * AB_IN + 3 * A_W + h * HD + 64 + lane]);
            Ob[(row0 + t) * DM + h * HD + lane] = (bf16)f2bf(v0 * r * nw[lane] * g0 * sigmoidf_(g0));
            Ob[(row0 + t) * DM + h * HD + 64 + lane] = (bf16)f2bf(v1 * r * nw[64 + lane] * g1 * sigmoidf_(g1)); }
        LDS_WAIT(); __syncthreads();
    }
}

constexpr float SB_CUT = -160.f;
__device__ __forceinline__ void sb_phase(Frame& F, const bf16* P0, bf16* Ob) {
    const int tid = F.tid, wid = F.wave, lane = F.lane, r32 = lane & 31, hi = lane >> 5;
    LAS char* lds = (LAS char*)F.lds;
    const int vb0 = (int)(uintptr_t)(lds + ATT_V_OFF) + v_rd_base(lane);
    KVDma dm; kv_dma_init(dm, AB_IN, AB_IN, wid, lane);
    constexpr int NQB = SEQ / 256, NU = BATCH * B_HEADS * NQB;
    for (int rd = 0; ; ++rd) {
        const int idx = (rd & 1) ? rd * F.G + (F.G - 1 - F.bid) : rd * F.G + F.bid;
        if (rd * F.G >= NU) break;
        if (idx >= NU) continue;
        const int qb = NQB - 1 - idx / (BATCH * B_HEADS), bh = idx % (BATCH * B_HEADS), head = bh % B_HEADS, b = bh / B_HEADS;
        const size_t rowb = (size_t)b * SEQ; const int q0 = qb * 256;
        const bf16* Kh = P0 + rowb * AB_IN + 4 * A_W + B_W + head * HD; const bf16* Vh = Kh + B_W;
        const int tw0 = q0 + wid * 32, t = tw0 + r32;
        bf16x8 qr[8]; load_q(qr, P0 + (rowb + t) * AB_IN + 4 * A_W + head * HD + hi * 8);
        float R = 0.f; f32x16 o[4] = {};
        const int jtop = (q0 + 254) >> 6;
        LAS unsigned* dflag = (LAS unsigned*)(lds + ATT_X_OFF);
        if (lane == 0) { dflag[wid] = 0u; dflag[8 + wid] = 0u; }
        LDS_WAIT(); __syncthreads();
        kv_dma(dm, Kh + (size_t)jtop * KVBLK * AB_IN, Vh + (size_t)jtop * KVBLK * AB_IN, lds, 0, wid);
        int buf = 0;
        for (int j = jtop; j >= 0; --j, buf = ATT_BUF - buf) {
            VM_WAIT(); __syncthreads();
            { unsigned alld = 1u;
#pragma unroll
              for (int w = 0; w < NWAVES; ++w) alld &= dflag[((j + 1) & 1) * 8 + w];
              if (__builtin_amdgcn_readfirstlane(alld)) break; }
            if (j > 0) kv_dma(dm, Kh + (size_t)(j - 1) * KVBLK * AB_IN, Vh + (size_t)(j - 1) * KVBLK * AB_IN, lds, ATT_BUF - buf, wid);
            const int k0 = j * KVBLK;
            if (k0 < tw0 + 31) {
                f32x16 p0, p1; qkt(p0, p1, lds + buf + ATT_K_OFF, qr, r32, hi);
                const bool need_mask = (k0 + 63 >= tw0);
                float L0[16], L1[16];
#pragma unroll
                for (int r = 0; r < 16; ++r) {
                    const float z0 = p0[r] * ATT_C, z1 = p1[r] * ATT_C;
                    float l0 = -(fmaxf(z0, 0.f) + __builtin_amdgcn_logf(1.f + __builtin_amdgcn_exp2f(-fabsf(z0))));
                    float l1 = -(fmaxf(z1, 0.f) + __builtin_amdgcn_logf(1.f + __builtin_amdgcn_exp2f(-fabsf(z1))));
                    if (need_mask) { if (k0 + crow(r, hi) >= t) l0 = 0.f; if (k0 + 32 + crow(r, hi) >= t) l1 = 0.f; }
                    L0[r] = l0; L1[r] = l1; p0[r] = z0 + l0; p1[r] = z1 + l1;
                }
                SBAR();
                float Sg[16];
#pragma unroll
                for (int gi = 0; gi < 4; ++gi) {
                    const float a = (L0[4 * gi] + L0[4 * gi + 1]) + (L0[4 * gi + 2] + L0[4 * gi + 3]), c = (L1[4 * gi] + L1[4 * gi + 1]) + (L1[4 * gi + 2] + L1[4 * gi + 3]);
                    auto ra = __builtin_amdgcn_permlane32_swap(__float_as_uint(a), __float_as_uint(a), false, false);
                    auto rc = __builtin_amdgcn_permlane32_swap(__float_as_uint(c), __float_as_uint(c), false, false);
                    Sg[2 * gi] = __uint_as_float(ra[0]); Sg[2 * gi + 1] = __uint_as_float(ra[1]); Sg[8 + 2 * gi] = __uint_as_float(rc[0]); Sg[8 + 2 * gi + 1] = __uint_as_float(rc[1]);
                }
                float run = R;
#pragma unroll
                for (int s = 15; s >= 0; --s) { const float tt = run; run += Sg[s]; Sg[s] = tt; }
                const float Rn = run;
                SBAR();
#pragma unroll
                for (int gi = 0; gi < 4; ++gi) {
                    float base0 = hi ? Sg[2 * gi + 1] : Sg[2 * gi], base1 = hi ? Sg[8 + 2 * gi + 1] : Sg[8 + 2 * gi];
                    float r3 = base0, r2 = r3 + L0[4 * gi + 3], r1 = r2 + L0[4 * gi + 2], r0 = r1 + L0[4 * gi + 1];
                    p0[4 * gi + 3] = __builtin_amdgcn_exp2f(p0[4 * gi + 3] + r3); p0[4 * gi + 2] = __builtin_amdgcn_exp2f(p0[4 * gi + 2] + r2);
                    p0[4 * gi + 1] = __builtin_amdgcn_exp2f(p0[4 * gi + 1] + r1); p0[4 * gi + 0] = __builtin_amdgcn_exp2f(p0[4 * gi + 0] + r0);
                    r3 = base1; r2 = r3 + L1[4 * gi + 3]; r1 = r2 + L1[4 * gi + 2]; r0 = r1 + L1[4 * gi + 1];
                    p1[4 * gi + 3] = __builtin_amdgcn_exp2f(p1[4 * gi + 3] + r3); p1[4 * gi + 2] = __builtin_amdgcn_exp2f(p1[4 * gi + 2] + r2);
                    p1[4 * gi + 1] = __builtin_amdgcn_exp2f(p1[4 * gi + 1] + r1); p1[4 * gi + 0] = __builtin_amdgcn_exp2f(p1[4 * gi + 0] + r0);
                }
                R = Rn;
                { const unsigned dn = __all(R < SB_CUT) ? 1u : 0u; if (lane == 0) dflag[(j & 1) * 8 + wid] = dn; }
                if (need_mask) {
#pragma unroll
                    for (int r = 0; r < 16; ++r) { if (k0 + crow(r, hi) >= t) p0[r] = 0.f; if (k0 + 32 + crow(r, hi) >= t) p1[r] = 0.f; }
                }
                bf16x8 pa0, pa1, pa2, pa3; pack_p(p0, p1, pa0, pa1, pa2, pa3);
                pv_d0(o, vb0 + buf, pa0, pa1, pa2, pa3);
            }
        }
        bf16* Ow = Ob + (rowb + tw0) * DM + A_W + head * HD;
#pragma unroll
        for (int r = 0; r < 16; ++r) { const int orow = crow(r, hi);
#pragma unroll
            for (int d0 = 0; d0 < 4; ++d0) Ow[(size_t)orow * DM + d0 * 32 + r32] = (bf16)f2bf(o[d0][r]); }
    }
}

constexpr int P1_KC = 4096, P1_VC = 4608, P1_KS = 5120, P1_VS = 5632, P1_KW = 6144, P1_VW = 6656, P1_GL = 7168;
__device__ __forceinline__ void nsa_rope_phase(Frame& F, const bf16* P1, const float* TAB, bf16* QROT, bf16* KSROT, bf16* KWROT, bf16* OVL) {
    const int gw = F.bid * NWAVES + F.wave, NGW = F.G * NWAVES, lane = F.lane, hsub = lane >> 3, d0 = (lane & 7) * 8;
    for (int m = gw; m < MTOK; m += NGW) {
        const int t = m & (SEQ - 1);
        const f32x4 c0 = *(const f32x4*)(TAB + (size_t)t * 128 + d0), c1 = *(const f32x4*)(TAB + (size_t)t * 128 + d0 + 4);
        const f32x4 s0 = *(const f32x4*)(TAB + (size_t)t * 128 + 64 + d0), s1 = *(const f32x4*)(TAB + (size_t)t * 128 + 64 + d0 + 4);
        const float cs[8] = {c0.x, c0.y, c0.z, c0.w, c1.x, c1.y, c1.z, c1.w}, sn[8] = {s0.x, s0.y, s0.z, s0.w, s1.x, s1.y, s1.z, s1.w};
        const bf16* row = P1 + (size_t)m * NSA_INP;
#pragma unroll
        for (int hb = 0; hb < 5; ++hb) {
            const int hh = hb * 8 + hsub;
            const bf16* src; bf16* dst;
            if (hh < 32) { src = row + hh * HD; dst = QROT + (size_t)m * DM + hh * HD; }
            else if (hh < 36) { src = row + P1_KS + (hh - 32) * HD; dst = KSROT + (size_t)m * KVW + (hh - 32) * HD; }
            else { src = row + P1_KW + (hh - 36) * HD; dst = KWROT + (size_t)m * KVW + (hh - 36) * HD; }
            const v4u a = *(const v4u*)(src + d0), bq = *(const v4u*)(src + 64 + d0);
            const unsigned aw[4] = {a.x, a.y, a.z, a.w}, bw[4] = {bq.x, bq.y, bq.z, bq.w}; unsigned o1[4], o2[4];
#pragma unroll
            for (int q = 0; q < 4; ++q) { const float x1l = bflo(aw[q]), x1h = bfhi(aw[q]), x2l = bflo(bw[q]), x2h = bfhi(bw[q]);
                o1[q] = pk2(x1l * cs[2 * q] - x2l * sn[2 * q], x1h * cs[2 * q + 1] - x2h * sn[2 * q + 1]);
                o2[q] = pk2(x2l * cs[2 * q] + x1l * sn[2 * q], x2h * cs[2 * q + 1] + x1h * sn[2 * q + 1]); }
            *(v4u*)(dst + d0) = (v4u){o1[0], o1[1], o1[2], o1[3]}; *(v4u*)(dst + 64 + d0) = (v4u){o2[0], o2[1], o2[2], o2[3]};
        }
    }
    for (int i = F.bid * NTHR + F.tid; i < NCMPP * NSLC; i += F.G * NTHR) { const int n = i / NSLC, j = i % NSLC;
        OVL[i] = (n < NCMP && n >= 4 * j - 1 && n <= 4 * j + 3) ? (bf16)0x3f80u : (bf16)0u; }
}
constexpr int CM_A = 0, CM_B = 17408, CM_H = 17408 + 34816;
__device__ __forceinline__ void nsa_compress_phase(Frame& F, const bf16* P1, const float* pos, const bf16* W1t, const bf16* W2t, bf16* KCMP, bf16* VCMP) {
    LAS char* lds = (LAS char*)F.lds;
    const int tid = F.tid, wid = F.wave, lane = F.lane, fr = lane & 15, fq = lane >> 4;
    for (int item = F.bid; item < 128; item += F.G) {
        const int nt = item & 7, g = (item >> 3) & 3, b = (item >> 5) & 1, which = item >> 6;
        const bf16* w1 = W1t + (size_t)which * HD * 32 * HD; const bf16* w2 = W2t + (size_t)which * HD * HD;
        const float* posw = pos + (size_t)which * 32 * HD;
        f32x4 acc[4];
#pragma unroll
        for (int k = 0; k < 4; ++k) acc[k] = (f32x4){0.f, 0.f, 0.f, 0.f};
        for (int l = 0; l < 32; ++l) {
            { const int r = tid >> 3, ch = (tid & 7) * 16, n = nt * 64 + r; unsigned w[8];
              if (n < NCMP) { const bf16* src = P1 + ((size_t)b * SEQ + 16 * n + l) * NSA_INP + P1_KC + which * KVW + g * HD + ch;
                  const v4u x0 = *(const v4u*)src, x1 = *(const v4u*)(src + 8); const unsigned xs[8] = {x0.x, x0.y, x0.z, x0.w, x1.x, x1.y, x1.z, x1.w};
#pragma unroll
                  for (int q = 0; q < 8; ++q) w[q] = pk2(bflo(xs[q]) + posw[l * HD + ch + 2 * q], bfhi(xs[q]) + posw[l * HD + ch + 2 * q + 1]);
              } else {
#pragma unroll
                  for (int q = 0; q < 8; ++q) w[q] = 0u; }
              LAS v4u* dst = (LAS v4u*)(lds + CM_A + r * 272 + ch * 2); dst[0] = (v4u){w[0], w[1], w[2], w[3]}; dst[1] = (v4u){w[4], w[5], w[6], w[7]}; }
            { const int e = tid >> 2, ch = (tid & 3) * 32; const bf16* src = w1 + (size_t)e * 32 * HD + l * HD + ch;
              const v4u x0 = *(const v4u*)src, x1 = *(const v4u*)(src + 8), x2 = *(const v4u*)(src + 16), x3 = *(const v4u*)(src + 24);
              LAS v4u* dst = (LAS v4u*)(lds + CM_B + e * 272 + ch * 2); dst[0] = x0; dst[1] = x1; dst[2] = x2; dst[3] = x3; }
            LDS_WAIT(); __syncthreads();
#pragma unroll
            for (int k = 0; k < 4; ++k) { const int tau = wid + 8 * k, ni = tau >> 3, ei = tau & 7;
                acc[k] += mma_tile<128>(lds + CM_A + ni * 16 * 272, 272, lds + CM_B + ei * 16 * 272, 272, fr, fq); }
            LDS_WAIT(); __syncthreads();
        }
#pragma unroll
        for (int k = 0; k < 4; ++k) { const int tau = wid + 8 * k, ni = tau >> 3, ei = tau & 7;
#pragma unroll
            for (int i = 0; i < 4; ++i) *(LAS unsigned short*)(lds + CM_H + (16 * ni + 4 * fq + i) * 272 + (16 * ei + fr) * 2) = (unsigned short)f2bf(gelu1(acc[k][i])); }
        { const int f = tid >> 2, ch = (tid & 3) * 32; const bf16* src = w2 + (size_t)f * HD + ch;
          const v4u x0 = *(const v4u*)src, x1 = *(const v4u*)(src + 8), x2 = *(const v4u*)(src + 16), x3 = *(const v4u*)(src + 24);
          LAS v4u* dst = (LAS v4u*)(lds + CM_B + f * 272 + ch * 2); dst[0] = x0; dst[1] = x1; dst[2] = x2; dst[3] = x3; }
        LDS_WAIT(); __syncthreads();
        bf16* outp = which ? VCMP : KCMP;
#pragma unroll
        for (int k = 0; k < 4; ++k) { const int tau = wid + 8 * k, ni = tau >> 3, fi = tau & 7;
            const f32x4 a2 = mma_tile<128>(lds + CM_H + ni * 16 * 272, 272, lds + CM_B + fi * 16 * 272, 272, fr, fq);
#pragma unroll
            for (int i = 0; i < 4; ++i) { const int n = nt * 64 + 16 * ni + 4 * fq + i;
                outp[(((size_t)b * NCMPP + n) * NSA_G + g) * HD + 16 * fi + fr] = (n < NCMP) ? (bf16)f2bf(a2[i]) : (bf16)0u; } }
        LDS_WAIT(); __syncthreads();
    }
}
__device__ __forceinline__ unsigned pick4(const unsigned (&a)[4], int i) { return i == 0 ? a[0] : (i == 1 ? a[1] : (i == 2 ? a[2] : a[3])); }
template <int MODE>
__device__ __forceinline__ void nsa_attn_phase(Frame& F, const bf16* P1, const bf16* Qsrc, const bf16* Ksrc, const bf16* Vsrc, const unsigned* SEL, float* O32, float* IMP, bf16* Ob, bool probe_nostore = false) {
    const int tid = F.tid, wid = F.wave, lane = F.lane, r32 = lane & 31, hi = lane >> 5;
    LAS char* lds = (LAS char*)F.lds;
    LAS float* wsc = (LAS float*)(lds + ATT_WS_OFF + wid * 256);
    const int vb0 = (int)(uintptr_t)(lds + ATT_V_OFF) + v_rd_base(lane);
    KVDma dm; kv_dma_init(dm, MODE <= 1 ? NSA_G * HD : KVW, MODE == 0 ? NSA_G * HD : (MODE == 1 ? NSLC : NSA_INP), wid, lane);
    constexpr int NTB = SEQ / 32, NU = BATCH * NSA_G * NTB;
    for (int rd = 0; ; ++rd) {
        const int idx = (rd & 1) ? rd * F.G + (F.G - 1 - F.bid) : rd * F.G + F.bid;
        if (rd * F.G >= NU) break;
        if (idx >= NU) continue;
        const int tb = NTB - 1 - idx / (BATCH * NSA_G), bg = idx % (BATCH * NSA_G), g = bg % NSA_G, b = bg / NSA_G;
        const size_t rowb = (size_t)b * SEQ; const int t0 = tb * 32;
        const int t = (MODE == 2) ? t0 + 4 * wid + (r32 >> 3) : t0 + r32, head = (MODE == 2) ? g * NSA_R + (r32 & 7) : g * NSA_R + wid;
        const bf16* Kh; const bf16* Vh; long ldk, ldv; int jlo, jhi;
        if (MODE <= 1) { Kh = Ksrc + ((size_t)b * NCMPP * NSA_G + g) * HD; ldk = NSA_G * HD; jlo = 0; jhi = (t0 >> 4) >> 6;
            if (MODE == 0) { Vh = Vsrc + ((size_t)b * NCMPP * NSA_G + g) * HD; ldv = NSA_G * HD; } else { Vh = Vsrc; ldv = NSLC; } }
        else { Kh = Ksrc + rowb * KVW + g * HD; ldk = KVW; Vh = P1 + rowb * NSA_INP + (MODE == 2 ? P1_VS : P1_VW) + g * HD; ldv = NSA_INP;
            jhi = (t0 + 31) >> 6; jlo = (MODE == 2) ? 0 : ((t0 - (WINDOW - 1) > 0 ? t0 - (WINDOW - 1) : 0) >> 6); }
        bf16x8 qr[8]; load_q(qr, Qsrc + (rowb + t) * (MODE <= 1 ? NSA_INP : DM) + head * HD + hi * 8);
        unsigned selw[4] = {0u, 0u, 0u, 0u}, uni[4] = {~0u, ~0u, ~0u, ~0u}, wn[4] = {~0u, ~0u, ~0u, ~0u};
        if (MODE == 2) { const v4u sv = *(const v4u*)(SEL + ((rowb + t) * NSA_G + g) * 4); selw[0] = sv.x; selw[1] = sv.y; selw[2] = sv.z; selw[3] = sv.w;
            LAS unsigned* un = (LAS unsigned*)(lds + ATT_X_OFF);
#pragma unroll
            for (int q = 0; q < 4; ++q) { unsigned x = selw[q]; x |= __shfl_xor(x, 8); x |= __shfl_xor(x, 16); wn[q] = __builtin_amdgcn_readfirstlane(x); if (lane == 0) un[wid * 4 + q] = wn[q]; }
            LDS_WAIT(); __syncthreads();
#pragma unroll
            for (int q = 0; q < 4; ++q) { unsigned x = 0u;
#pragma unroll
                for (int w = 0; w < NWAVES; ++w) x |= un[w * 4 + q];
                uni[q] = __builtin_amdgcn_readfirstlane(x); } }
        float m_reg = -1e30f, l_reg = 0.f; f32x16 o[4] = {};
        const int cur = t >> 6;
#define NSA_NEXT(jj) do { if (MODE == 2) { while ((jj) <= jhi && !((pick4(uni, (jj) >> 5) >> ((jj) & 31)) & 1u)) ++(jj); } } while (0)
        int j = jlo; NSA_NEXT(j);
        __syncthreads();
        if (j <= jhi) kv_dma(dm, Kh + (size_t)j * KVBLK * ldk, Vh + (size_t)j * KVBLK * ldv, lds, 0, wid);
        int buf = 0;
        while (j <= jhi) {
            int jn = j + 1; NSA_NEXT(jn);
            const int k0 = j * KVBLK;
            VM_WAIT(); __syncthreads();
            if (jn <= jhi) kv_dma(dm, Kh + (size_t)jn * KVBLK * ldk, Vh + (size_t)jn * KVBLK * ldv, lds, ATT_BUF - buf, wid);
            if (MODE == 2 && !((pick4(wn, j >> 5) >> (j & 31)) & 1u)) { j = jn; buf = ATT_BUF - buf; continue; }
            f32x16 p0, p1; qkt(p0, p1, lds + buf + ATT_K_OFF, qr, r32, hi);
            constexpr float NINF = -__builtin_inff();
            if (MODE <= 1) { if (!(16 * (k0 + 63) + 31 <= t0)) {
#pragma unroll
                    for (int r = 0; r < 16; ++r) { if (!(16 * (k0 + crow(r, hi)) + 31 <= t)) p0[r] = NINF; if (!(16 * (k0 + 32 + crow(r, hi)) + 31 <= t)) p1[r] = NINF; } } }
            else if (MODE == 2) { const bool mine = (pick4(selw, j >> 5) >> (j & 31)) & 1u; const int lim = mine ? (j < cur ? 0x7fffffff : t) : -1;
#pragma unroll
                for (int r = 0; r < 16; ++r) { if (k0 + crow(r, hi) > lim) p0[r] = NINF; if (k0 + 32 + crow(r, hi) > lim) p1[r] = NINF; } }
            else { if (!((k0 > t0 + 31 - WINDOW) && (k0 + 63 <= t0))) {
#pragma unroll
                    for (int r = 0; r < 16; ++r) { const int ka = k0 + crow(r, hi), kb = ka + 32;
                        if (!(ka <= t && ka > t - WINDOW)) p0[r] = NINF; if (!(kb <= t && kb > t - WINDOW)) p1[r] = NINF; } } }
            float alpha; softmax_tile(p0, p1, m_reg, l_reg, alpha);
            rescale_o(o, alpha, wsc, r32, hi);
            bf16x8 pa0, pa1, pa2, pa3; pack_p(p0, p1, pa0, pa1, pa2, pa3);
            pv_d0(o, vb0 + buf, pa0, pa1, pa2, pa3);
            j = jn; buf = ATT_BUF - buf;
        }
#undef NSA_NEXT
        { float fac = l_reg > 0.f ? __builtin_amdgcn_rcpf(l_reg) : 0.f;
          if (MODE != 1) { const int br = MODE == 0 ? 0 : (MODE == 2 ? 1 : 2); fac *= sigmoidf_(bf2f(P1[(rowb + t) * NSA_INP + P1_GL + head * 3 + br])); }
          if (hi == 0) wsc[32 + r32] = fac; LDS_WAIT(); }
        if (MODE == 1) {
            float fc[16];
#pragma unroll
            for (int r = 0; r < 16; ++r) fc[r] = wsc[32 + crow(r, hi)];
            LDS_WAIT(); __syncthreads();
#pragma unroll
            for (int r = 0; r < 16; ++r) { const int orow = crow(r, hi);
#pragma unroll
                for (int d0 = 0; d0 < 4; ++d0) *(LAS float*)(lds + ((wid * 32 + orow) * 128 + d0 * 32 + r32) * 4) = o[d0][r] * fc[r]; }
            LDS_WAIT(); __syncthreads();
            { const int tok = tid >> 4, j8 = (tid & 15) * 8; f32x4 s0 = {0.f, 0.f, 0.f, 0.f}, s1 = {0.f, 0.f, 0.f, 0.f};
#pragma unroll
              for (int w = 0; w < 8; ++w) { const LAS f32x4* pp = (const LAS f32x4*)(lds + ((w * 32 + tok) * 128 + j8) * 4); s0 += pp[0]; s1 += pp[1]; }
              f32x4* dst = (f32x4*)(IMP + ((rowb + t0 + tok) * NSA_G + g) * NSLC + j8); dst[0] = s0; dst[1] = s1; }
            LDS_WAIT(); __syncthreads();
        } else {
#pragma unroll
            for (int r = 0; r < 16; ++r) { const int orow = crow(r, hi); const float fc = wsc[32 + orow];
                const size_t off = (MODE == 2) ? (rowb + t0 + 4 * wid + (orow >> 3)) * DM + (g * NSA_R + (orow & 7)) * HD + r32 : (rowb + t0 + orow) * DM + head * HD + r32;
#pragma unroll
                for (int d0 = 0; d0 < 4; ++d0) {
                    if (MODE == 0) O32[off + d0 * 32] = o[d0][r] * fc;
                    else if (MODE == 2) { if (!probe_nostore) O32[off + d0 * 32] += o[d0][r] * fc; }
                    else Ob[off + d0 * 32] = (bf16)f2bf(O32[off + d0 * 32] + o[d0][r] * fc); } }
            LDS_WAIT();
        }
    }
}
__device__ __forceinline__ void nsa_topk_phase(Frame& F, const float* IMP, unsigned* SEL) {
    LAS float* sc = (LAS float*)(F.lds + F.wave * 1024);
    const int gw = F.bid * NWAVES + F.wave, NGW = F.G * NWAVES, lane = F.lane;
    for (int it = gw; it < MTOK * NSA_G; it += NGW) {
        const int m = it / NSA_G, t = m & (SEQ - 1), cur = t >> 6;
        const float* ip = IMP + (size_t)it * NSLC;
        const float a0 = ip[lane], a1 = ip[64 + lane];
        sc[lane] = a0; sc[64 + lane] = a1; LDS_WAIT();
        const int j0 = lane, j1 = lane + 64;
        const bool f0 = (j0 == 0) || (j0 == cur) || (j0 == cur - 1), f1 = (j1 == cur) || (j1 == cur - 1);
        const bool c0 = !f0 && j0 <= cur, c1 = !f1 && j1 <= cur;
        const int nforced = cur >= 2 ? 3 : cur + 1, slots = NTOP - nforced;
        int rk0 = 0, rk1 = 0;
        const int ncand_hi = cur < NSLC ? cur : NSLC - 1;
        for (int i = 1; i <= ncand_hi; ++i) {
            const bool fi = (i == cur) || (i == cur - 1); if (fi) continue;
            const float v = sc[i];
            rk0 += (v > a0 || (v == a0 && i < j0)) ? 1 : 0; rk1 += (v > a1 || (v == a1 && i < j1)) ? 1 : 0;
        }
        const bool s0 = (f0 && j0 <= cur) || (c0 && rk0 < slots), s1 = (f1 && j1 <= cur) || (c1 && rk1 < slots);
        const unsigned long long m0 = __ballot(s0), m1 = __ballot(s1);
        if (lane == 0) { v4u w = {(unsigned)m0, (unsigned)(m0 >> 32), (unsigned)m1, (unsigned)(m1 >> 32)}; *(v4u*)(SEL + (size_t)it * 4) = w; }
        LDS_WAIT();
    }
}

#ifndef STAGE
#define STAGE 3
#endif
#define ZERO_OB_PHASE PH_BEGIN { v4u z = {0u, 0u, 0u, 0u}; v4u* p = (v4u*)Ob; const long n = (long)MTOK * DM / 8; \
            for (long i = (long)F.bid * NTHR + F.tid; i < n; i += (long)F.G * NTHR) p[i] = z; } PH_END
#define MIXER0_PHASES \
    PH_BEGIN REP(10) hgrn_phase_a(F, BIG, (const float*)(ws + WS_LB), (bf16*)(ws + WS_QT), (float*)(ws + WS_OINTRA), (float*)(ws + WS_DS), (float*)(ws + WS_DEC)); \
             REP(11) sb_phase(F, BIG, Ob); PH_END \
    PH_BEGIN REP(12) hgrn_phase_b(F, (const float*)(ws + WS_DS), (const float*)(ws + WS_DEC), (bf16*)(ws + WS_SPREV)); PH_END \
    PH_BEGIN REP(13) hgrn_phase_c(F, BIG, (const bf16*)(ws + WS_QT), (const float*)(ws + WS_OINTRA), (const bf16*)(ws + WS_SPREV), args.in[IN_HGRN_NW], Ob); PH_END
#if STAGE <= 2
#define MIXER1_PHASES ZERO_OB_PHASE
#else
#define MIXER1_PHASES \
    PH_BEGIN REP(14) { nsa_rope_phase(F, BIG, (const float*)(ws + WS_ROPE), (bf16*)(ws + WS_QROT), (bf16*)(ws + WS_KSROT), (bf16*)(ws + WS_KWROT), (bf16*)(ws + WS_OVL)); \
             nsa_compress_phase(F, BIG, args.in[IN_NSA_CMP_POS], (const bf16*)(ws + WS_W_C1), (const bf16*)(ws + WS_W_C2), (bf16*)(ws + WS_KCMP), (bf16*)(ws + WS_VCMP)); } PH_END \
    PH_BEGIN REP(15) { nsa_attn_phase<0>(F, BIG, BIG, (const bf16*)(ws + WS_KCMP), (const bf16*)(ws + WS_VCMP), nullptr, (float*)(ws + WS_O32), nullptr, nullptr); \
             nsa_attn_phase<1>(F, BIG, BIG, (const bf16*)(ws + WS_KCMP), (const bf16*)(ws + WS_OVL), nullptr, nullptr, (float*)(ws + WS_IMP), nullptr); } PH_END \
    PH_BEGIN REP(16) nsa_topk_phase(F, (const float*)(ws + WS_IMP), (unsigned*)(ws + WS_SEL)); PH_END \
    PH_BEGIN REP(18) nsa_attn_phase<2>(F, BIG, (const bf16*)(ws + WS_QROT), (const bf16*)(ws + WS_KSROT), nullptr, (const unsigned*)(ws + WS_SEL), (float*)(ws + WS_O32), nullptr, nullptr, r_ > 0); PH_END \
    PH_BEGIN REP(17) nsa_attn_phase<3>(F, BIG, (const bf16*)(ws + WS_QROT), (const bf16*)(ws + WS_KWROT), nullptr, nullptr, (float*)(ws + WS_O32), nullptr, Ob); PH_END
#endif
#ifndef REPMASK
#define REPMASK 0u
#endif
#define REP(gid) for (int r_ = 0; r_ <= (int)((REPMASK >> (gid)) & 1u); ++r_)
#define PH_BEGIN if (pc >= lo && pc < hi) { F.fresh();
#define PH_END   if (pc + 1 < hi) { XcdBarrier bb_ = bar; asm volatile("" : "+s"(bb_.bar), "+s"(bb_.x)); xcd_barrier(bb_); } } ++pc;
template <int l>
__device__ __forceinline__ void layer_body(Frame& F, const Args& args, const XcdBarrier& bar, int& pc, const int lo, const int hi) {
    unsigned char* ws = args.ws;
    bf16* HB = (bf16*)(ws + WS_HB); bf16* Y = (bf16*)(ws + WS_Y); float* H32 = args.out;
    bf16* BIG = (bf16*)(ws + WS_BIG); bf16* Gm = (bf16*)(ws + WS_G); bf16* Ob = (bf16*)(ws + WS_O);
    bf16* XQ = (bf16*)(ws + WS_XQ); bf16* XO = (bf16*)(ws + WS_XO);
        PH_BEGIN REP(1) {
            const int N = l == 0 ? AB_IN : NSA_INP;
            pg8::Gemm g{HB, l == 0 ? (const bf16*)(ws + WS_W_ABIN) : (const bf16*)(ws + WS_W_NSAIN), MTOK, N, DM};
            pg8::StaticOrder S; S.init(MTOK, N, F.G, F.bid);
            pg8::EpiBf16<0> E{BIG, N, nullptr, 0, 0, 1.f};
            pg8::gemm_phase<pg8::EpiBf16<0>, pg8::StaticOrder, PG8_ALIGN, PG8_SP2>(F.lds + RING_OFF, g, S, E);
        } PH_END
#if STAGE <= 1
        ZERO_OB_PHASE
#else
        if (l == 0) {
            MIXER0_PHASES
        } else {
            MIXER1_PHASES
        }
#endif
        PH_BEGIN REP(2) {
            pg8::Gemm g{Ob, l == 0 ? (const bf16*)(ws + WS_W_ABOUT) : (const bf16*)(ws + WS_W_NSAOUT), MTOK, DM, DM};
            pg8::StaticOrder S; S.init(MTOK, DM, F.G, F.bid);
            if (l == 0) { pg8::EpiResBf E{Y, HB, DM, DN_ALPHA};
                pg8::gemm_phase<pg8::EpiResBf, pg8::StaticOrder, PG8_ALIGN, PG8_SP2>(F.lds + RING_OFF, g, S, E); }
            else { pg8::EpiResLn E{Y, (const float*)(ws + WS_STATS), args.in[IN_LN_G] + (size_t)2 * DM, args.in[IN_LN_B] + (size_t)2 * DM, DM, DN_ALPHA};
                pg8::gemm_phase<pg8::EpiResLn, pg8::StaticOrder, PG8_ALIGN, PG8_SP2>(F.lds + RING_OFF, g, S, E); }
        } PH_END
        PH_BEGIN REP(7) ln_phase(F, Y, args.in[IN_LN_G] + (size_t)(l * 3 + 0) * DM, args.in[IN_LN_B] + (size_t)(l * 3 + 0) * DM, nullptr, HB, (float*)(ws + WS_STATS)); PH_END
        PH_BEGIN REP(3) {
            {   pg8::Gemm g{HB, (const bf16*)(ws + WS_W_XQ) + (size_t)l * XW * DM, MTOK, XW, DM};
                pg8::RangeOrder S; S.init(MTOK, XW, 0, 128, F.bid);
                pg8::EpiBf16<0> E{XQ, XW, nullptr, 0, 0, 1.f};
                pg8::gemm_phase<pg8::EpiBf16<0>, pg8::RangeOrder, PG8_ALIGN, PG8_SP2>(F.lds + RING_OFF, g, S, E); }
            {   pg8::Gemm g{(const bf16*)(ws + WS_MEMB), (const bf16*)(ws + WS_W_XKV) + (size_t)l * 2 * XW * DM, BATCH * NMEM, 2 * XW, DM};
                pg8::RangeOrder S; S.init(BATCH * NMEM, 2 * XW, 128, 8, F.bid);
                pg8::EpiBf16<0> E{(bf16*)(ws + WS_XKV) + (size_t)l * BATCH * NMEM * 2 * XW, 2 * XW, nullptr, 0, 0, 1.f};
                pg8::gemm_phase<pg8::EpiBf16<0>, pg8::RangeOrder, PG8_ALIGN, PG8_SP2>(F.lds + RING_OFF, g, S, E); }
        } PH_END
        PH_BEGIN REP(9) xattn_phase(F, XQ, (const bf16*)(ws + WS_XKV) + (size_t)l * BATCH * NMEM * 2 * XW, XO); PH_END
        PH_BEGIN REP(4) {
            pg8::Gemm g{XO, (const bf16*)(ws + WS_W_XO) + (size_t)l * DM * XW, MTOK, DM, XW};
            pg8::StaticOrder S; S.init(MTOK, DM, F.G, F.bid);
            pg8::EpiResLn E{Y, (const float*)(ws + WS_STATS), args.in[IN_LN_G] + (size_t)(l * 3 + 0) * DM, args.in[IN_LN_B] + (size_t)(l * 3 + 0) * DM, DM, DN_ALPHA};
            pg8::gemm_phase<pg8::EpiResLn, pg8::StaticOrder, PG8_ALIGN, PG8_SP2>(F.lds + RING_OFF, g, S, E);
        } PH_END
        PH_BEGIN REP(7) ln_phase(F, Y, args.in[IN_LN_G] + (size_t)(l * 3 + 1) * DM, args.in[IN_LN_B] + (size_t)(l * 3 + 1) * DM, nullptr, HB, (float*)(ws + WS_STATS)); PH_END
        PH_BEGIN REP(5) {
            pg8::Gemm g{HB, (const bf16*)(ws + WS_W_UP) + (size_t)l * DFF2 * DM, MTOK, DFF2, DM};
            pg8::StaticOrder S; S.init(MTOK, DFF2, F.G, F.bid);
            pg8::EpiBf16<0> E{BIG, DFF2, nullptr, 0, 0, 1.f};
            pg8::gemm_phase<pg8::EpiBf16<0>, pg8::StaticOrder, PG8_ALIGN, PG8_SP2>(F.lds + RING_OFF, g, S, E);
        } PH_END
#if (REPMASK >> 20) & 1
        PH_BEGIN {
            pg8::Gemm g{HB, (const bf16*)(ws + WS_W_UP) + (size_t)l * DFF2 * DM, MTOK, DFF2, DM};
            pg8::ZeroOrder S; S.init(MTOK, DFF2, F.G, F.bid);
            pg8::EpiBf16<0> E{Gm, DFF2, nullptr, 0, 0, 1.f};
            pg8::gemm_phase<pg8::EpiBf16<0>, pg8::ZeroOrder, PG8_ALIGN, PG8_SP2>(F.lds + RING_OFF, g, S, E);
        } PH_END
#endif
        PH_BEGIN REP(8) convglu_phase(F, BIG, args.in[IN_FFN_CONV] + (size_t)l * 3 * DFF, Gm); PH_END
        PH_BEGIN REP(6) {
            pg8::Gemm g{Gm, (const bf16*)(ws + WS_W_DOWN) + (size_t)l * DM * DFF, MTOK, DM, DFF};
            pg8::StaticOrder S; S.init(MTOK, DM, F.G, F.bid);
            pg8::EpiResLn E{Y, (const float*)(ws + WS_STATS), args.in[IN_LN_G] + (size_t)(l * 3 + 1) * DM, args.in[IN_LN_B] + (size_t)(l * 3 + 1) * DM, DM, DN_ALPHA};
            pg8::gemm_phase<pg8::EpiResLn, pg8::StaticOrder, PG8_ALIGN, PG8_SP2>(F.lds + RING_OFF, g, S, E);
        } PH_END
        PH_BEGIN REP(7) ln_phase(F, Y, args.in[IN_LN_G] + (size_t)(l * 3 + 2) * DM, args.in[IN_LN_B] + (size_t)(l * 3 + 2) * DM, l == 1 ? H32 : nullptr, HB, (float*)(ws + WS_STATS)); PH_END
}
__global__ void __launch_bounds__(NTHR, 2) mega_fwd(Args args) {
    extern __shared__ __attribute__((aligned(16))) unsigned char lds_raw[];
    Frame F;
    F.lds = (LAS unsigned char*)lds_raw; F.ws = args.ws;
    F.tid = threadIdx.x; F.lane = F.tid & 63; F.wave = __builtin_amdgcn_readfirstlane(F.tid >> 6); F.G = gridDim.x;
    unsigned char* ws = args.ws;
    gu32* ctl = (gu32*)(ws + WS_CTL);
    for (int u = F.tid; u < (LDS_BYTES - LDSCTL_OFF) / 4; u += NTHR) ((LAS unsigned*)(F.lds + LDSCTL_OFF))[u] = 0u;
    __syncthreads();
    volatile LAS unsigned* MISC = (volatile LAS unsigned*)(F.lds + MISC_OFF);
    XcdBarrier bar = xcd_barrier_post((unsigned*)(ctl + CW_BAR), MISC + 8);
    const int lo = args.ph_lo, hi = args.ph_hi; int pc = 0;
    bf16* HB = (bf16*)(ws + WS_HB); bf16* Y = (bf16*)(ws + WS_Y); float* H32 = args.out;
    bf16* BIG = (bf16*)(ws + WS_BIG); bf16* Gm = (bf16*)(ws + WS_G); bf16* Ob = (bf16*)(ws + WS_O);
    bf16* XQ = (bf16*)(ws + WS_XQ); bf16* XO = (bf16*)(ws + WS_XO);

    PH_BEGIN REP(0) p0_prologue(F, args); PH_END

    layer_body<0>(F, args, bar, pc, lo, hi);
    layer_body<1>(F, args, bar, pc, lo, hi);
}

extern "C" void kernel_launch(void* const* d_in, const int* in_sizes, int n_in, void* d_out, int out_size, void* d_ws, size_t ws_size, hipStream_t stream) {
    static int grid = 0;
    if (grid == 0) {
        if (n_in != 19 || in_sizes[0] != MTOK * DM || out_size != MTOK * DM || ws_size < WS_END) {
            fprintf(stderr, "kernel_launch: shape mismatch n_in %d in0 %d out %d ws %zu (need %zu)\n", n_in, n_in > 0 ? in_sizes[0] : -1, out_size, ws_size, (size_t)WS_END); grid = -1; return; }
        int dev = 0, cus = 0, per_cu = 0;
        if (hipGetDevice(&dev) != hipSuccess || hipDeviceGetAttribute(&cus, hipDeviceAttributeMultiprocessorCount, dev) != hipSuccess) { grid = -1; return; }
        if (hipFuncSetAttribute((const void*)mega_fwd, hipFuncAttributeMaxDynamicSharedMemorySize, LDS_BYTES) != hipSuccess) { fprintf(stderr, "kernel_launch: hipFuncSetAttribute failed\n"); grid = -1; return; }
        if (hipOccupancyMaxActiveBlocksPerMultiprocessor(&per_cu, (const void*)mega_fwd, NTHR, LDS_BYTES) != hipSuccess || per_cu < 1)
            fprintf(stderr, "kernel_launch: note: occupancy query reports %d workgroups per CU\n", per_cu);
        (void)hipGetLastError();
        grid = cus;
    }
    if (grid < 0) return;
    if (hipMemsetAsync((char*)d_ws + WS_CTL, 0, CTL_ZERO_BYTES, stream) != hipSuccess) { fprintf(stderr, "kernel_launch: memset failed\n"); return; }
    Args a{};
    for (int i = 0; i < 19; ++i) a.in[i] = (const float*)d_in[i];
    a.out = (float*)d_out; a.ws = (unsigned char*)d_ws; a.ph_lo = 0; a.ph_hi = 1 << 20;
    hipLaunchKernelGGL(mega_fwd, dim3(grid), dim3(NTHR), LDS_BYTES, stream, a);
    const hipError_t le = hipPeekAtLastError();
    if (le != hipSuccess) fprintf(stderr, "kernel_launch: launch failed: %s\n", hipGetErrorName(le));
}
```

Before: 14.31 ms.

## Fold LayerNorm into downstream GEMM epilogues via atomic row sums and weight folding

Removes the standalone LayerNorm passes between GEMMs. Residual epilogues now accumulate per-row sum and sum-of-squares with fixed-point 64-bit atomics. The LN gain is folded into the next GEMM's weights during the transposed prologue, along with column-sum and bias terms, so consuming GEMMs read the unnormalized Y and apply mean/rstd correction in their epilogue. Additional changes include bf16 intermediates in the hgrn path and an attention LDS remap, at the cost of variance-from-moments precision risk and atomic traffic.

```diff
diff --git a/kernel.hip b/kernel.hip
--- a/kernel.hip
+++ b/kernel.hip
@@ -161,6 +161,88 @@
                     const f32x4 o0 = (y0 - mean) * rstd * gv[bj][0] + bv[bj][0] + acc[ai][bj][m][0], o1 = (y1 - mean) * rstd * gv[bj][1] + bv[bj][1] + acc[ai][bj][m][1];
                     u32x4 w; w.x = cvt_pk_bf16(o0[0], o0[1]); w.y = cvt_pk_bf16(o0[2], o0[3]); w.z = cvt_pk_bf16(o1[0], o1[1]); w.w = cvt_pk_bf16(o1[2], o1[3]);
                     *(u32x4*)(Y + off + bj * HALF) = w; } }
+    }
+};
+
+constexpr float RS_SCALE = 1048576.0f, RS_INV = 1.0f / 1048576.0f;
+__device__ __forceinline__ void row_stats(const long long* rs, int row, float& mean, float& rstd) {
+    const long long a = rs[2 * (size_t)row], b = rs[2 * (size_t)row + 1];
+    mean = (float)a * (RS_INV / 4096.0f); const float var = (float)b * (RS_INV / 4096.0f) - mean * mean; rstd = 1.0f / sqrtf(var + 1e-5f);
+}
+constexpr float FOLD_SCALE = 4294967296.0f, FOLD_INV = 1.0f / 4294967296.0f;
+struct EpiBf16Ln {
+    static constexpr bool PERM = true, AFTER_DRAIN = false;
+    bf16_t* O; int ldc; const long long* rs; const long long* cs; const long long* b2;
+    __device__ __forceinline__ void operator()(const f32x4 (&acc)[2][2][4][2], const Unit& u, int wr, int wc, int fr, int fq) const {
+        const int row0 = u.pm * BM + wr * 64 + fr, col0 = u.pn * BM + wc * 32 + 8 * fq;
+        f32x4 cv[2][2], bv[2][2];
+#pragma unroll
+        for (int bj = 0; bj < 2; ++bj)
+#pragma unroll
+            for (int n = 0; n < 2; ++n)
+#pragma unroll
+                for (int q = 0; q < 4; ++q) { cv[bj][n][q] = (float)cs[col0 + bj * HALF + 4 * n + q] * FOLD_INV; bv[bj][n][q] = (float)b2[col0 + bj * HALF + 4 * n + q] * FOLD_INV; }
+#pragma unroll
+        for (int ai = 0; ai < 2; ++ai)
+#pragma unroll
+            for (int m = 0; m < 4; ++m) { const int row = row0 + ai * HALF + m * 16; float mean, rstd; row_stats(rs, row, mean, rstd);
+                bf16_t* rowp = O + (size_t)row * ldc + col0;
+#pragma unroll
+                for (int bj = 0; bj < 2; ++bj) { const f32x4 v0 = (acc[ai][bj][m][0] - cv[bj][0] * mean) * rstd + bv[bj][0], v1 = (acc[ai][bj][m][1] - cv[bj][1] * mean) * rstd + bv[bj][1];
+                    u32x4 w; w.x = cvt_pk_bf16(v0[0], v0[1]); w.y = cvt_pk_bf16(v0[2], v0[3]); w.z = cvt_pk_bf16(v1[0], v1[1]); w.w = cvt_pk_bf16(v1[2], v1[3]);
+                    *(u32x4*)(rowp + bj * HALF) = w; } }
+    }
+};
+__device__ __forceinline__ void row_sums_add(long long* rso, int row, const f32x4& a, const f32x4& b, const f32x4& c, const f32x4& d, int fq) {
+    float s1 = ((a[0] + a[1]) + (a[2] + a[3])) + ((b[0] + b[1]) + (b[2] + b[3])) + ((c[0] + c[1]) + (c[2] + c[3])) + ((d[0] + d[1]) + (d[2] + d[3]));
+    float s2 = ((a[0] * a[0] + a[1] * a[1]) + (a[2] * a[2] + a[3] * a[3])) + ((b[0] * b[0] + b[1] * b[1]) + (b[2] * b[2] + b[3] * b[3]))
+             + ((c[0] * c[0] + c[1] * c[1]) + (c[2] * c[2] + c[3] * c[3])) + ((d[0] * d[0] + d[1] * d[1]) + (d[2] * d[2] + d[3] * d[3]));
+    s1 += __shfl_xor(s1, 16); s1 += __shfl_xor(s1, 32); s2 += __shfl_xor(s2, 16); s2 += __shfl_xor(s2, 32);
+    if (fq == 0) { atomicAdd((unsigned long long*)(rso + 2 * (size_t)row), (unsigned long long)(long long)rintf(s1 * RS_SCALE)); atomicAdd((unsigned long long*)(rso + 2 * (size_t)row + 1), (unsigned long long)(long long)rintf(s2 * RS_SCALE)); }
+}
+struct EpiRes0 {
+    static constexpr bool PERM = true, AFTER_DRAIN = false;
+    bf16_t* Y; const bf16_t* res; int ldc; float alpha; long long* rso;
+    __device__ __forceinline__ void operator()(const f32x4 (&acc)[2][2][4][2], const Unit& u, int wr, int wc, int fr, int fq) const {
+        const int row0 = u.pm * BM + wr * 64 + fr, col0 = u.pn * BM + wc * 32 + 8 * fq;
+#pragma unroll
+        for (int ai = 0; ai < 2; ++ai)
+#pragma unroll
+            for (int m = 0; m < 4; ++m) { const int row = row0 + ai * HALF + m * 16; const size_t off = (size_t)row * ldc + col0; f32x4 o[2][2];
+#pragma unroll
+                for (int bj = 0; bj < 2; ++bj) { const u32x4 r = *(const u32x4*)(res + off + bj * HALF);
+                    f32x4 y0, y1;
+                    y0[0] = __builtin_bit_cast(float, r.x << 16); y0[1] = __builtin_bit_cast(float, r.x & 0xffff0000u); y0[2] = __builtin_bit_cast(float, r.y << 16); y0[3] = __builtin_bit_cast(float, r.y & 0xffff0000u);
+                    y1[0] = __builtin_bit_cast(float, r.z << 16); y1[1] = __builtin_bit_cast(float, r.z & 0xffff0000u); y1[2] = __builtin_bit_cast(float, r.w << 16); y1[3] = __builtin_bit_cast(float, r.w & 0xffff0000u);
+                    o[bj][0] = y0 * alpha + acc[ai][bj][m][0]; o[bj][1] = y1 * alpha + acc[ai][bj][m][1];
+                    u32x4 w; w.x = cvt_pk_bf16(o[bj][0][0], o[bj][0][1]); w.y = cvt_pk_bf16(o[bj][0][2], o[bj][0][3]); w.z = cvt_pk_bf16(o[bj][1][0], o[bj][1][1]); w.w = cvt_pk_bf16(o[bj][1][2], o[bj][1][3]);
+                    *(u32x4*)(Y + off + bj * HALF) = w; }
+                row_sums_add(rso, row, o[0][0], o[0][1], o[1][0], o[1][1], fq); }
+    }
+};
+struct EpiResLn2 {
+    static constexpr bool PERM = true, AFTER_DRAIN = false;
+    bf16_t* Y; const long long* rsi; const float* g; const float* b; int ldc; float alpha; long long* rso;
+    __device__ __forceinline__ void operator()(const f32x4 (&acc)[2][2][4][2], const Unit& u, int wr, int wc, int fr, int fq) const {
+        const int row0 = u.pm * BM + wr * 64 + fr, col0 = u.pn * BM + wc * 32 + 8 * fq;
+        f32x4 gv[2][2], bv[2][2];
+#pragma unroll
+        for (int bj = 0; bj < 2; ++bj)
+#pragma unroll
+            for (int n = 0; n < 2; ++n) { gv[bj][n] = *(const f32x4*)(g + col0 + bj * HALF + 4 * n) * alpha; bv[bj][n] = *(const f32x4*)(b + col0 + bj * HALF + 4 * n) * alpha; }
+#pragma unroll
+        for (int ai = 0; ai < 2; ++ai)
+#pragma unroll
+            for (int m = 0; m < 4; ++m) { const int row = row0 + ai * HALF + m * 16; const size_t off = (size_t)row * ldc + col0; float mean, rstd; row_stats(rsi, row, mean, rstd); f32x4 o[2][2];
+#pragma unroll
+                for (int bj = 0; bj < 2; ++bj) { const u32x4 r = *(const u32x4*)(Y + off + bj * HALF);
+                    f32x4 y0, y1;
+                    y0[0] = __builtin_bit_cast(float, r.x << 16); y0[1] = __builtin_bit_cast(float, r.x & 0xffff0000u); y0[2] = __builtin_bit_cast(float, r.y << 16); y0[3] = __builtin_bit_cast(float, r.y & 0xffff0000u);
+                    y1[0] = __builtin_bit_cast(float, r.z << 16); y1[1] = __builtin_bit_cast(float, r.z & 0xffff0000u); y1[2] = __builtin_bit_cast(float, r.w << 16); y1[3] = __builtin_bit_cast(float, r.w & 0xffff0000u);
+                    o[bj][0] = (y0 - mean) * rstd * gv[bj][0] + bv[bj][0] + acc[ai][bj][m][0]; o[bj][1] = (y1 - mean) * rstd * gv[bj][1] + bv[bj][1] + acc[ai][bj][m][1];
+                    u32x4 w; w.x = cvt_pk_bf16(o[bj][0][0], o[bj][0][1]); w.y = cvt_pk_bf16(o[bj][0][2], o[bj][0][3]); w.z = cvt_pk_bf16(o[bj][1][0], o[bj][1][1]); w.w = cvt_pk_bf16(o[bj][1][2], o[bj][1][3]);
+                    *(u32x4*)(Y + off + bj * HALF) = w; }
+                row_sums_add(rso, row, o[0][0], o[0][1], o[1][0], o[1][1], fq); }
     }
 };
 template <class Epi, class Sched, bool ALIGN_EPI = false, bool SP2 = false>
@@ -300,8 +382,12 @@
 constexpr float LN_EPS = 1e-5f, RMS_EPS = 1e-6f;
 constexpr float DN_ALPHA = 1.41421356237309515f;
 constexpr size_t MiB = (size_t)1 << 20;
-constexpr size_t WS_CTL = 0, CTL_ZERO_BYTES = 1 * MiB;
-constexpr size_t WS_W_ABIN = 1 * MiB;
+constexpr size_t WS_CTL = 0, CTL_ZERO_BYTES = 4 * MiB;
+constexpr size_t WS_FOLD = 64 * 1024;
+constexpr int FO_XQ = 0, FO_UP = 2 * 512, FO_NSA = FO_UP + 2 * 22016, FO_N = FO_NSA + 7424;
+constexpr size_t WS_RSUM = 1 * MiB;
+static_assert(WS_FOLD + (size_t)2 * FO_N * 8 <= WS_RSUM && WS_RSUM + (size_t)6 * 16384 * 2 * 8 <= CTL_ZERO_BYTES, "CTL map");
+constexpr size_t WS_W_ABIN = 4 * MiB;
 constexpr size_t WS_W_ABOUT = WS_W_ABIN + 112 * MiB;
 constexpr size_t WS_W_NSAIN = WS_W_ABOUT + 32 * MiB;
 constexpr size_t WS_W_NSAOUT = WS_W_NSAIN + 58 * MiB;
@@ -450,8 +536,10 @@
 
 constexpr int ATT_D = 128, KVBLK = 64;
 constexpr int SHM_V = KVBLK * ATT_D * 2, SHM_K = KVBLK * ATT_D * 2;
-constexpr int ATT_K_OFF = 0, ATT_V_OFF = SHM_K, ATT_BUF = SHM_K + SHM_V, ATT_WS_OFF = 2 * ATT_BUF;
+constexpr int ATT_K_OFF = 0, ATT_V_OFF = SHM_K, ATT_BUF = SHM_K + SHM_V, ATT_SET = 2 * ATT_BUF;
+constexpr int ATT_WS_OFF = RING_BYTES + 512;
 constexpr int ATT_X_OFF = ATT_WS_OFF + NWAVES * 256;
+static_assert(2 * ATT_SET <= RING_BYTES && ATT_X_OFF + 1024 <= LDS_BYTES, "attention LDS map");
 #define KSWZ(row, colB) ((row) * 256 + ((colB) ^ (((row) & 7) << 4)))
 __device__ __forceinline__ int crow(int r, int hi) { return (r & 3) + 8 * (r >> 2) + 4 * hi; }
 __device__ __forceinline__ int v_st(int k, int c) { const int kk = (k & ~0xC) | ((k & 4) << 1) | ((k & 8) >> 1); return ((kk >> 3) * 4 + (c >> 5)) * 512 + ((kk & 7) * 32 + (c & 31)) * 2; }
@@ -544,6 +632,12 @@
     ps = __uint_as_float(rr[0]) + __uint_as_float(rr[1]); }
   l_reg = l_reg * alpha + ps;
 }
+__device__ __forceinline__ void attn_finish(f32x16& p0, f32x16& p1, f32x16* o, float& m_reg, float& l_reg, LAS float* wsc, int vb, int r32, int hi) {
+  float alpha; softmax_tile(p0, p1, m_reg, l_reg, alpha);
+  rescale_o(o, alpha, wsc, r32, hi);
+  bf16x8 pa0, pa1, pa2, pa3; pack_p(p0, p1, pa0, pa1, pa2, pa3);
+  pv_d0(o, vb, pa0, pa1, pa2, pa3);
+}
 __device__ __forceinline__ void load_q(bf16x8* qr, const bf16* Qw) {
 #pragma unroll
   for (int d0 = 0; d0 < 8; ++d0) qr[d0] = *(const bf16x8*)(Qw + d0 * 16);
@@ -572,6 +666,31 @@
         *(GAS v4u*)(WT + (size_t)(n0 + n) * K + k0 + 8 * c) = o; }
     LDS_WAIT(); asm volatile("" ::: "memory");
 }
+__device__ __forceinline__ void p0_transpose_item_fold(const float* W, int K, int N, bf16* WT, LAS float* scr, int item, int lane, const float* g, const float* b, long long* cs, long long* b2) {
+    const int nblk = N / 32, kb = item / nblk, nb = item % nblk, k0 = 64 * kb, n0 = 32 * nb;
+#pragma unroll 8
+    for (int i = 0; i < 32; ++i) { const int kk = 2 * i + (lane >> 5); scr[kk * 33 + (lane & 31)] = W[(size_t)(k0 + kk) * N + n0 + (lane & 31)]; }
+    LDS_WAIT(); asm volatile("" ::: "memory");
+    const int c = lane & 7;
+    const f32x4 g0 = *(const f32x4*)(g + k0 + 8 * c), g1 = *(const f32x4*)(g + k0 + 8 * c + 4), b0 = *(const f32x4*)(b + k0 + 8 * c), b1 = *(const f32x4*)(b + k0 + 8 * c + 4);
+    const float gg[8] = {g0.x, g0.y, g0.z, g0.w, g1.x, g1.y, g1.z, g1.w}, bb[8] = {b0.x, b0.y, b0.z, b0.w, b1.x, b1.y, b1.z, b1.w};
+#pragma unroll
+    for (int j = 0; j < 4; ++j) { const int n = (lane >> 3) + 8 * j; const LAS float* s = scr + (8 * c) * 33 + n;
+        float sc = 0.f, sb = 0.f; unsigned w[4];
+#pragma unroll
+        for (int q = 0; q < 4; ++q) { const float x0 = s[(2 * q) * 33], x1 = s[(2 * q + 1) * 33]; const unsigned r0 = f2bf(x0 * gg[2 * q]), r1 = f2bf(x1 * gg[2 * q + 1]);
+            w[q] = r0 | (r1 << 16); sc += bf2f((unsigned short)r0) + bf2f((unsigned short)r1); sb += x0 * bb[2 * q] + x1 * bb[2 * q + 1]; }
+        *(GAS v4u*)(WT + (size_t)(n0 + n) * K + k0 + 8 * c) = (v4u){w[0], w[1], w[2], w[3]};
+        sc += __shfl_xor(sc, 1); sc += __shfl_xor(sc, 2); sc += __shfl_xor(sc, 4); sb += __shfl_xor(sb, 1); sb += __shfl_xor(sb, 2); sb += __shfl_xor(sb, 4);
+        if (c == 0) { atomicAdd((unsigned long long*)(cs + n0 + n), (unsigned long long)(long long)rintf(sc * pg8::FOLD_SCALE)); atomicAdd((unsigned long long*)(b2 + n0 + n), (unsigned long long)(long long)rintf(sb * pg8::FOLD_SCALE)); } }
+    LDS_WAIT(); asm volatile("" ::: "memory");
+}
+__device__ __forceinline__ void transpose_mat_fold(Frame& F, const float* W, int K, int N, bf16* WT, const float* g, const float* b, long long* cs, long long* b2) {
+    LAS float* scr = (LAS float*)(F.lds + RING_OFF + F.wave * 16384);
+    const int gw = F.bid * NWAVES + F.wave, NGW = F.G * NWAVES;
+    const int nitems = (K / 64) * (N / 32);
+    for (int it = gw; it < nitems; it += NGW) p0_transpose_item_fold(W, K, N, WT, scr, it, F.lane, g, b, cs, b2);
+}
 __device__ __forceinline__ void transpose_mat(Frame& F, const float* W, int K, int N, bf16* WT) {
     LAS float* scr = (LAS float*)(F.lds + RING_OFF + F.wave * 16384);
     const int gw = F.bid * NWAVES + F.wave, NGW = F.G * NWAVES;
@@ -588,13 +707,14 @@
     unsigned char* ws = F.ws;
     transpose_mat(F, A.in[IN_AB_W_IN], DM, AB_IN, (bf16*)(ws + WS_W_ABIN));
     transpose_mat(F, A.in[IN_AB_W_OUT], DM, DM, (bf16*)(ws + WS_W_ABOUT));
-    transpose_mat(F, A.in[IN_NSA_W_IN], DM, NSA_IN, (bf16*)(ws + WS_W_NSAIN));
+    long long* cs = (long long*)(ws + WS_FOLD); long long* b2 = cs + FO_N;
+    transpose_mat_fold(F, A.in[IN_NSA_W_IN], DM, NSA_IN, (bf16*)(ws + WS_W_NSAIN), A.in[IN_LN_G] + 2 * DM, A.in[IN_LN_B] + 2 * DM, cs + FO_NSA, b2 + FO_NSA);
     transpose_mat(F, A.in[IN_NSA_W_OUT], DM, DM, (bf16*)(ws + WS_W_NSAOUT));
     for (int l = 0; l < 2; ++l) {
-        transpose_mat(F, A.in[IN_XA_WQ] + (size_t)l * DM * XW, DM, XW, (bf16*)(ws + WS_W_XQ) + (size_t)l * XW * DM);
+        transpose_mat_fold(F, A.in[IN_XA_WQ] + (size_t)l * DM * XW, DM, XW, (bf16*)(ws + WS_W_XQ) + (size_t)l * XW * DM, A.in[IN_LN_G] + (size_t)(3 * l) * DM, A.in[IN_LN_B] + (size_t)(3 * l) * DM, cs + FO_XQ + l * XW, b2 + FO_XQ + l * XW);
         transpose_mat(F, A.in[IN_XA_WKV] + (size_t)l * DM * 2 * XW, DM, 2 * XW, (bf16*)(ws + WS_W_XKV) + (size_t)l * 2 * XW * DM);
         transpose_mat(F, A.in[IN_XA_WO] + (size_t)l * XW * DM, XW, DM, (bf16*)(ws + WS_W_XO) + (size_t)l * DM * XW);
-        transpose_mat(F, A.in[IN_FFN_UP] + (size_t)l * DM * DFF2, DM, DFF2, (bf16*)(ws + WS_W_UP) + (size_t)l * DFF2 * DM);
+        transpose_mat_fold(F, A.in[IN_FFN_UP] + (size_t)l * DM * DFF2, DM, DFF2, (bf16*)(ws + WS_W_UP) + (size_t)l * DFF2 * DM, A.in[IN_LN_G] + (size_t)(3 * l + 1) * DM, A.in[IN_LN_B] + (size_t)(3 * l + 1) * DM, cs + FO_UP + l * DFF2, b2 + FO_UP + l * DFF2);
         transpose_mat(F, A.in[IN_FFN_DOWN] + (size_t)l * DFF * DM, DFF, DM, (bf16*)(ws + WS_W_DOWN) + (size_t)l * DM * DFF);
         transpose_mat(F, A.in[IN_NSA_CMP_W1] + (size_t)l * 32 * HD * HD, 32 * HD, HD, (bf16*)(ws + WS_W_C1) + (size_t)l * HD * 32 * HD);
         transpose_mat(F, A.in[IN_NSA_CMP_W2] + (size_t)l * HD * HD, HD, HD, (bf16*)(ws + WS_W_C2) + (size_t)l * HD * HD);
@@ -610,7 +730,7 @@
       for (int i = F.bid * NTHR + F.tid; i < A_W; i += F.G * NTHR) { const float a = lbp[i], b = lbp[A_W + i], m = fmaxf(a, b), ea = __expf(a - m), eb = __expf(b - m); lbo[i] = ea / (ea + eb); } }
 }
 
-__device__ __forceinline__ void ln_phase(Frame& F, const bf16* Y, const float* g, const float* b, float* h32, bf16* hb, float* stats) {
+__device__ __forceinline__ void ln_phase(Frame& F, const bf16* Y, const float* g, const float* b, float* h32) {
     const int gw = F.bid * NWAVES + F.wave, NGW = F.G * NWAVES;
     for (int m = gw; m < MTOK; m += NGW) {
         const v4u* yr = (const v4u*)(Y + (size_t)m * DM) + F.lane;
@@ -626,16 +746,13 @@
 #pragma unroll
             for (int q = 0; q < 8; ++q) { v[j][q] -= mean; s2 += v[j][q] * v[j][q]; }
         const float rstd = 1.f / sqrtf(wave_sum(s2) * (1.f / DM) + LN_EPS);
-        if (F.lane == 0) { stats[2 * m] = mean; stats[2 * m + 1] = rstd; }
 #pragma unroll
         for (int j = 0; j < 8; ++j) { const int c0 = 8 * F.lane + 512 * j;
             const f32x4 g0 = *(const f32x4*)(g + c0), g1 = *(const f32x4*)(g + c0 + 4), b0 = *(const f32x4*)(b + c0), b1 = *(const f32x4*)(b + c0 + 4);
             f32x4 r0, r1;
             r0.x = v[j][0] * rstd * g0.x + b0.x; r0.y = v[j][1] * rstd * g0.y + b0.y; r0.z = v[j][2] * rstd * g0.z + b0.z; r0.w = v[j][3] * rstd * g0.w + b0.w;
             r1.x = v[j][4] * rstd * g1.x + b1.x; r1.y = v[j][5] * rstd * g1.y + b1.y; r1.z = v[j][6] * rstd * g1.z + b1.z; r1.w = v[j][7] * rstd * g1.w + b1.w;
-            if (h32) { *(f32x4*)(h32 + (size_t)m * DM + c0) = r0; *(f32x4*)(h32 + (size_t)m * DM + c0 + 4) = r1; }
-            v4u w; w.x = pk2(r0.x, r0.y); w.y = pk2(r0.z, r0.w); w.z = pk2(r1.x, r1.y); w.w = pk2(r1.z, r1.w);
-            *(v4u*)(hb + (size_t)m * DM + c0) = w; }
+            *(f32x4*)(h32 + (size_t)m * DM + c0) = r0; *(f32x4*)(h32 + (size_t)m * DM + c0 + 4) = r1; }
     }
 }
 
@@ -724,7 +841,7 @@
 constexpr int HG_CH = 64, HG_NC = SEQ / HG_CH, HG_ITEMS = BATCH * A_HEADS * HG_NC;
 constexpr int HG_QT = 0, HG_KT = 17408, HG_KH = 34816, HG_VT = 53248, HG_PT = 71680, HG_SEG = 80896;
 constexpr int HG_SP = 17408, HG_OT = 52224;
-__device__ __forceinline__ void hgrn_phase_a(Frame& F, const bf16* P0, const float* lbv, bf16* QTg, float* OINTRA, float* DS, float* DEC) {
+__device__ __forceinline__ void hgrn_phase_a(Frame& F, const bf16* P0, const float* lbv, bf16* QTg, bf16* OINTRA, bf16* DS, float* DEC) {
     LAS char* lds = (LAS char*)F.lds;
     const int tid = F.tid, wid = F.wave, lane = F.lane, fr = lane & 15, fq = lane >> 4;
     const int d = tid & 127, sq = tid >> 7;
@@ -770,18 +887,18 @@
         LDS_WAIT(); __syncthreads();
 #pragma unroll
         for (int k = 0; k < 4; ++k) { const int tau = wid + 8 * k, ti = tau >> 3, vi = tau & 7;
-            const f32x4 acc = mma_tile<64>(lds + HG_PT + ti * 16 * 144, 144, lds + HG_VT + vi * 16 * 144, 144, fr, fq);
-#pragma unroll
-            for (int i = 0; i < 4; ++i) OINTRA[(row0 + 16 * ti + 4 * fq + i) * A_W + h * HD + 16 * vi + fr] = acc[i]; }
+            const f32x4 acc = mma_tile<64>(lds + HG_VT + vi * 16 * 144, 144, lds + HG_PT + ti * 16 * 144, 144, fr, fq);
+            v2u w; w.x = pk2(acc[0], acc[1]); w.y = pk2(acc[2], acc[3]);
+            *(v2u*)(OINTRA + (row0 + 16 * ti + fr) * A_W + h * HD + 16 * vi + 4 * fq) = w; }
 #pragma unroll
         for (int k = 0; k < 8; ++k) { const int tau = wid + 8 * k, vi = tau >> 3, ki = tau & 7;
-            const f32x4 acc = mma_tile<64>(lds + HG_VT + vi * 16 * 144, 144, lds + HG_KH + ki * 16 * 144, 144, fr, fq);
-#pragma unroll
-            for (int i = 0; i < 4; ++i) DS[((size_t)it * HD + 16 * vi + 4 * fq + i) * HD + 16 * ki + fr] = acc[i]; }
+            const f32x4 acc = mma_tile<64>(lds + HG_KH + ki * 16 * 144, 144, lds + HG_VT + vi * 16 * 144, 144, fr, fq);
+            v2u w; w.x = pk2(acc[0], acc[1]); w.y = pk2(acc[2], acc[3]);
+            *(v2u*)(DS + ((size_t)it * HD + 16 * vi + fr) * HD + 16 * ki + 4 * fq) = w; }
         LDS_WAIT(); __syncthreads();
     }
 }
-__device__ __forceinline__ void hgrn_phase_b(Frame& F, const float* DS, const float* DEC, bf16* SPREV) {
+__device__ __forceinline__ void hgrn_phase_b(Frame& F, const bf16* DS, const float* DEC, bf16* SPREV) {
     const int tid = F.tid, dvl = tid >> 5, dk4 = (tid & 31) * 4;
     for (int item = F.bid; item < BATCH * A_HEADS * 8; item += F.G) {
         const int sl = item & 7, bh = item >> 3, dv = sl * 16 + dvl;
@@ -789,7 +906,8 @@
         for (int c0 = 0; c0 < HG_NC; c0 += 8) {
             f32x4 ds[8], dc[8];
 #pragma unroll
-            for (int k = 0; k < 8; ++k) { const size_t it = (size_t)bh * HG_NC + c0 + k; ds[k] = *(const f32x4*)(DS + (it * HD + dv) * HD + dk4); dc[k] = *(const f32x4*)(DEC + it * HD + dk4); }
+            for (int k = 0; k < 8; ++k) { const size_t it = (size_t)bh * HG_NC + c0 + k; const v2u x = *(const v2u*)(DS + (it * HD + dv) * HD + dk4);
+                ds[k] = (f32x4){bflo(x.x), bfhi(x.x), bflo(x.y), bfhi(x.y)}; dc[k] = *(const f32x4*)(DEC + it * HD + dk4); }
 #pragma unroll
             for (int k = 0; k < 8; ++k) { const size_t it = (size_t)bh * HG_NC + c0 + k;
                 v2u w; w.x = pk2(S.x, S.y); w.y = pk2(S.z, S.w); *(v2u*)(SPREV + (it * HD + dv) * HD + dk4) = w;
@@ -797,7 +915,7 @@
         }
     }
 }
-__device__ __forceinline__ void hgrn_phase_c(Frame& F, const bf16* P0, const bf16* QTg, const float* OINTRA, const bf16* SPREV, const float* nw, bf16* Ob) {
+__device__ __forceinline__ void hgrn_phase_c(Frame& F, const bf16* P0, const bf16* QTg, const bf16* OINTRA, const bf16* SPREV, const float* nw, bf16* Ob) {
     LAS char* lds = (LAS char*)F.lds;
     const int tid = F.tid, wid = F.wave, lane = F.lane, fr = lane & 15, fq = lane >> 4;
     for (int it = F.bid; it < HG_ITEMS; it += F.G) {
@@ -811,10 +929,9 @@
         LDS_WAIT(); __syncthreads();
 #pragma unroll
         for (int k = 0; k < 4; ++k) { const int tau = wid + 8 * k, ti = tau >> 3, vi = tau & 7;
-            const f32x4 acc = mma_tile<128>(lds + HG_QT + ti * 16 * 272, 272, lds + HG_SP + vi * 16 * 272, 272, fr, fq);
-#pragma unroll
-            for (int i = 0; i < 4; ++i) { const int t = 16 * ti + 4 * fq + i, dv = 16 * vi + fr;
-                *(LAS float*)(lds + HG_OT + (t * 132 + dv) * 4) = acc[i] + OINTRA[(row0 + t) * A_W + h * HD + dv]; } }
+            const f32x4 acc = mma_tile<128>(lds + HG_SP + vi * 16 * 272, 272, lds + HG_QT + ti * 16 * 272, 272, fr, fq);
+            const int t = 16 * ti + fr, dv = 16 * vi + 4 * fq; const v2u oi = *(const v2u*)(OINTRA + (row0 + t) * A_W + h * HD + dv);
+            *(LAS f32x4*)(lds + HG_OT + (t * 132 + dv) * 4) = (f32x4){acc[0] + bflo(oi.x), acc[1] + bfhi(oi.x), acc[2] + bflo(oi.y), acc[3] + bfhi(oi.y)}; }
         LDS_WAIT(); __syncthreads();
 #pragma unroll
         for (int k = 0; k < 8; ++k) { const int t = wid * 8 + k;
@@ -1024,34 +1141,35 @@
         float m_reg = -1e30f, l_reg = 0.f; f32x16 o[4] = {};
         const int cur = t >> 6;
 #define NSA_NEXT(jj) do { if (MODE == 2) { while ((jj) <= jhi && !((pick4(uni, (jj) >> 5) >> ((jj) & 31)) & 1u)) ++(jj); } } while (0)
-        int j = jlo; NSA_NEXT(j);
+#define NSA_NEED(jj) (MODE != 2 || ((pick4(wn, (jj) >> 5) >> ((jj) & 31)) & 1u))
+#define NSA_MASK(P0, P1, JJ) do { const int k0 = (JJ) * KVBLK; constexpr float NINF = -__builtin_inff(); \
+            if (MODE <= 1) { if (!(16 * (k0 + 63) + 31 <= t0)) { \
+                    _Pragma("unroll") for (int r = 0; r < 16; ++r) { if (!(16 * (k0 + crow(r, hi)) + 31 <= t)) P0[r] = NINF; if (!(16 * (k0 + 32 + crow(r, hi)) + 31 <= t)) P1[r] = NINF; } } } \
+            else if (MODE == 2) { const bool mine = (pick4(selw, (JJ) >> 5) >> ((JJ) & 31)) & 1u; const int lim = mine ? ((JJ) < cur ? 0x7fffffff : t) : -1; \
+                _Pragma("unroll") for (int r = 0; r < 16; ++r) { if (k0 + crow(r, hi) > lim) P0[r] = NINF; if (k0 + 32 + crow(r, hi) > lim) P1[r] = NINF; } } \
+            else { if (!((k0 > t0 + 31 - WINDOW) && (k0 + 63 <= t0))) { \
+                    _Pragma("unroll") for (int r = 0; r < 16; ++r) { const int ka = k0 + crow(r, hi), kb = ka + 32; \
+                        if (!(ka <= t && ka > t - WINDOW)) P0[r] = NINF; if (!(kb <= t && kb > t - WINDOW)) P1[r] = NINF; } } } } while (0)
+        int ja = jlo; NSA_NEXT(ja); int jb = ja + 1; NSA_NEXT(jb);
         __syncthreads();
-        if (j <= jhi) kv_dma(dm, Kh + (size_t)j * KVBLK * ldk, Vh + (size_t)j * KVBLK * ldv, lds, 0, wid);
-        int buf = 0;
-        while (j <= jhi) {
-            int jn = j + 1; NSA_NEXT(jn);
-            const int k0 = j * KVBLK;
+        if (ja <= jhi) kv_dma(dm, Kh + (size_t)ja * KVBLK * ldk, Vh + (size_t)ja * KVBLK * ldv, lds, 0, wid);
+        if (jb <= jhi) kv_dma(dm, Kh + (size_t)jb * KVBLK * ldk, Vh + (size_t)jb * KVBLK * ldv, lds, ATT_BUF, wid);
+        int set = 0;
+        while (ja <= jhi) {
+            int jc = jb + 1; NSA_NEXT(jc); int jd = jc + 1; NSA_NEXT(jd);
             VM_WAIT(); __syncthreads();
-            if (jn <= jhi) kv_dma(dm, Kh + (size_t)jn * KVBLK * ldk, Vh + (size_t)jn * KVBLK * ldv, lds, ATT_BUF - buf, wid);
-            if (MODE == 2 && !((pick4(wn, j >> 5) >> (j & 31)) & 1u)) { j = jn; buf = ATT_BUF - buf; continue; }
-            f32x16 p0, p1; qkt(p0, p1, lds + buf + ATT_K_OFF, qr, r32, hi);
-            constexpr float NINF = -__builtin_inff();
-            if (MODE <= 1) { if (!(16 * (k0 + 63) + 31 <= t0)) {
-#pragma unroll
-                    for (int r = 0; r < 16; ++r) { if (!(16 * (k0 + crow(r, hi)) + 31 <= t)) p0[r] = NINF; if (!(16 * (k0 + 32 + crow(r, hi)) + 31 <= t)) p1[r] = NINF; } } }
-            else if (MODE == 2) { const bool mine = (pick4(selw, j >> 5) >> (j & 31)) & 1u; const int lim = mine ? (j < cur ? 0x7fffffff : t) : -1;
-#pragma unroll
-                for (int r = 0; r < 16; ++r) { if (k0 + crow(r, hi) > lim) p0[r] = NINF; if (k0 + 32 + crow(r, hi) > lim) p1[r] = NINF; } }
-            else { if (!((k0 > t0 + 31 - WINDOW) && (k0 + 63 <= t0))) {
-#pragma unroll
-                    for (int r = 0; r < 16; ++r) { const int ka = k0 + crow(r, hi), kb = ka + 32;
-                        if (!(ka <= t && ka > t - WINDOW)) p0[r] = NINF; if (!(kb <= t && kb > t - WINDOW)) p1[r] = NINF; } } }
-            float alpha; softmax_tile(p0, p1, m_reg, l_reg, alpha);
-            rescale_o(o, alpha, wsc, r32, hi);
-            bf16x8 pa0, pa1, pa2, pa3; pack_p(p0, p1, pa0, pa1, pa2, pa3);
-            pv_d0(o, vb0 + buf, pa0, pa1, pa2, pa3);
-            j = jn; buf = ATT_BUF - buf;
+            if (jc <= jhi) kv_dma(dm, Kh + (size_t)jc * KVBLK * ldk, Vh + (size_t)jc * KVBLK * ldv, lds, ATT_SET - set, wid);
+            if (jd <= jhi) kv_dma(dm, Kh + (size_t)jd * KVBLK * ldk, Vh + (size_t)jd * KVBLK * ldv, lds, ATT_SET - set + ATT_BUF, wid);
+            const bool nA = NSA_NEED(ja), nB = (jb <= jhi) && NSA_NEED(jb);
+            f32x16 a0, a1, b0, b1;
+            if (nA) qkt(a0, a1, lds + set + ATT_K_OFF, qr, r32, hi);
+            if (nB) qkt(b0, b1, lds + set + ATT_BUF + ATT_K_OFF, qr, r32, hi);
+            if (nA) { NSA_MASK(a0, a1, ja); attn_finish(a0, a1, o, m_reg, l_reg, wsc, vb0 + set, r32, hi); }
+            if (nB) { NSA_MASK(b0, b1, jb); attn_finish(b0, b1, o, m_reg, l_reg, wsc, vb0 + set + ATT_BUF, r32, hi); }
+            ja = jc; jb = jd; set = ATT_SET - set;
         }
+#undef NSA_MASK
+#undef NSA_NEED
 #undef NSA_NEXT
         { float fac = l_reg > 0.f ? __builtin_amdgcn_rcpf(l_reg) : 0.f;
           if (MODE != 1) { const int br = MODE == 0 ? 0 : (MODE == 2 ? 1 : 2); fac *= sigmoidf_(bf2f(P1[(rowb + t) * NSA_INP + P1_GL + head * 3 + br])); }
@@ -1116,18 +1234,18 @@
 #define ZERO_OB_PHASE PH_BEGIN { v4u z = {0u, 0u, 0u, 0u}; v4u* p = (v4u*)Ob; const long n = (long)MTOK * DM / 8; \
             for (long i = (long)F.bid * NTHR + F.tid; i < n; i += (long)F.G * NTHR) p[i] = z; } PH_END
 #define MIXER0_PHASES \
-    PH_BEGIN REP(10) hgrn_phase_a(F, BIG, (const float*)(ws + WS_LB), (bf16*)(ws + WS_QT), (float*)(ws + WS_OINTRA), (float*)(ws + WS_DS), (float*)(ws + WS_DEC)); \
+    PH_BEGIN REP(10) hgrn_phase_a(F, BIG, (const float*)(ws + WS_LB), (bf16*)(ws + WS_QT), (bf16*)(ws + WS_OINTRA), (bf16*)(ws + WS_DS), (float*)(ws + WS_DEC)); \
              REP(11) sb_phase(F, BIG, Ob); PH_END \
-    PH_BEGIN REP(12) hgrn_phase_b(F, (const float*)(ws + WS_DS), (const float*)(ws + WS_DEC), (bf16*)(ws + WS_SPREV)); PH_END \
-    PH_BEGIN REP(13) hgrn_phase_c(F, BIG, (const bf16*)(ws + WS_QT), (const float*)(ws + WS_OINTRA), (const bf16*)(ws + WS_SPREV), args.in[IN_HGRN_NW], Ob); PH_END
+    PH_BEGIN REP(12) hgrn_phase_b(F, (const bf16*)(ws + WS_DS), (const float*)(ws + WS_DEC), (bf16*)(ws + WS_SPREV)); PH_END \
+    PH_BEGIN REP(13) hgrn_phase_c(F, BIG, (const bf16*)(ws + WS_QT), (const bf16*)(ws + WS_OINTRA), (const bf16*)(ws + WS_SPREV), args.in[IN_HGRN_NW], Ob); PH_END
 #if STAGE <= 2
 #define MIXER1_PHASES ZERO_OB_PHASE
 #else
 #define MIXER1_PHASES \
     PH_BEGIN REP(14) { nsa_rope_phase(F, BIG, (const float*)(ws + WS_ROPE), (bf16*)(ws + WS_QROT), (bf16*)(ws + WS_KSROT), (bf16*)(ws + WS_KWROT), (bf16*)(ws + WS_OVL)); \
              nsa_compress_phase(F, BIG, args.in[IN_NSA_CMP_POS], (const bf16*)(ws + WS_W_C1), (const bf16*)(ws + WS_W_C2), (bf16*)(ws + WS_KCMP), (bf16*)(ws + WS_VCMP)); } PH_END \
-    PH_BEGIN REP(15) { nsa_attn_phase<0>(F, BIG, BIG, (const bf16*)(ws + WS_KCMP), (const bf16*)(ws + WS_VCMP), nullptr, (float*)(ws + WS_O32), nullptr, nullptr); \
-             nsa_attn_phase<1>(F, BIG, BIG, (const bf16*)(ws + WS_KCMP), (const bf16*)(ws + WS_OVL), nullptr, nullptr, (float*)(ws + WS_IMP), nullptr); } PH_END \
+    PH_BEGIN { REP(15) nsa_attn_phase<0>(F, BIG, BIG, (const bf16*)(ws + WS_KCMP), (const bf16*)(ws + WS_VCMP), nullptr, (float*)(ws + WS_O32), nullptr, nullptr); \
+             REP(15) nsa_attn_phase<1>(F, BIG, BIG, (const bf16*)(ws + WS_KCMP), (const bf16*)(ws + WS_OVL), nullptr, nullptr, (float*)(ws + WS_IMP), nullptr); } PH_END \
     PH_BEGIN REP(16) nsa_topk_phase(F, (const float*)(ws + WS_IMP), (unsigned*)(ws + WS_SEL)); PH_END \
     PH_BEGIN REP(18) nsa_attn_phase<2>(F, BIG, (const bf16*)(ws + WS_QROT), (const bf16*)(ws + WS_KSROT), nullptr, (const unsigned*)(ws + WS_SEL), (float*)(ws + WS_O32), nullptr, nullptr, r_ > 0); PH_END \
     PH_BEGIN REP(17) nsa_attn_phase<3>(F, BIG, (const bf16*)(ws + WS_QROT), (const bf16*)(ws + WS_KWROT), nullptr, nullptr, (float*)(ws + WS_O32), nullptr, Ob); PH_END
@@ -1144,12 +1262,17 @@
     bf16* HB = (bf16*)(ws + WS_HB); bf16* Y = (bf16*)(ws + WS_Y); float* H32 = args.out;
     bf16* BIG = (bf16*)(ws + WS_BIG); bf16* Gm = (bf16*)(ws + WS_G); bf16* Ob = (bf16*)(ws + WS_O);
     bf16* XQ = (bf16*)(ws + WS_XQ); bf16* XO = (bf16*)(ws + WS_XO);
+#define RS(k) ((long long*)(ws + WS_RSUM) + (size_t)(k) * MTOK * 2)
+#define LNG(k) (args.in[IN_LN_G] + (size_t)(k) * DM)
+#define LNB(k) (args.in[IN_LN_B] + (size_t)(k) * DM)
+    const long long* cs = (const long long*)(ws + WS_FOLD); const long long* b2 = cs + FO_N;
         PH_BEGIN REP(1) {
             const int N = l == 0 ? AB_IN : NSA_INP;
-            pg8::Gemm g{HB, l == 0 ? (const bf16*)(ws + WS_W_ABIN) : (const bf16*)(ws + WS_W_NSAIN), MTOK, N, DM};
             pg8::StaticOrder S; S.init(MTOK, N, F.G, F.bid);
-            pg8::EpiBf16<0> E{BIG, N, nullptr, 0, 0, 1.f};
-            pg8::gemm_phase<pg8::EpiBf16<0>, pg8::StaticOrder, PG8_ALIGN, PG8_SP2>(F.lds + RING_OFF, g, S, E);
+            if (l == 0) { pg8::Gemm g{HB, (const bf16*)(ws + WS_W_ABIN), MTOK, N, DM}; pg8::EpiBf16<0> E{BIG, N, nullptr, 0, 0, 1.f};
+                pg8::gemm_phase<pg8::EpiBf16<0>, pg8::StaticOrder, PG8_ALIGN, PG8_SP2>(F.lds + RING_OFF, g, S, E); }
+            else { pg8::Gemm g{Y, (const bf16*)(ws + WS_W_NSAIN), MTOK, N, DM}; pg8::EpiBf16Ln E{BIG, N, RS(2), cs + FO_NSA, b2 + FO_NSA};
+                pg8::gemm_phase<pg8::EpiBf16Ln, pg8::StaticOrder, PG8_ALIGN, PG8_SP2>(F.lds + RING_OFF, g, S, E); }
         } PH_END
 #if STAGE <= 1
         ZERO_OB_PHASE
@@ -1163,17 +1286,16 @@
         PH_BEGIN REP(2) {
             pg8::Gemm g{Ob, l == 0 ? (const bf16*)(ws + WS_W_ABOUT) : (const bf16*)(ws + WS_W_NSAOUT), MTOK, DM, DM};
             pg8::StaticOrder S; S.init(MTOK, DM, F.G, F.bid);
-            if (l == 0) { pg8::EpiResBf E{Y, HB, DM, DN_ALPHA};
-                pg8::gemm_phase<pg8::EpiResBf, pg8::StaticOrder, PG8_ALIGN, PG8_SP2>(F.lds + RING_OFF, g, S, E); }
-            else { pg8::EpiResLn E{Y, (const float*)(ws + WS_STATS), args.in[IN_LN_G] + (size_t)2 * DM, args.in[IN_LN_B] + (size_t)2 * DM, DM, DN_ALPHA};
-                pg8::gemm_phase<pg8::EpiResLn, pg8::StaticOrder, PG8_ALIGN, PG8_SP2>(F.lds + RING_OFF, g, S, E); }
+            if (l == 0) { pg8::EpiRes0 E{Y, HB, DM, DN_ALPHA, RS(0)};
+                pg8::gemm_phase<pg8::EpiRes0, pg8::StaticOrder, PG8_ALIGN, PG8_SP2>(F.lds + RING_OFF, g, S, E); }
+            else { pg8::EpiResLn2 E{Y, RS(2), LNG(2), LNB(2), DM, DN_ALPHA, RS(3)};
+                pg8::gemm_phase<pg8::EpiResLn2, pg8::StaticOrder, PG8_ALIGN, PG8_SP2>(F.lds + RING_OFF, g, S, E); }
         } PH_END
-        PH_BEGIN REP(7) ln_phase(F, Y, args.in[IN_LN_G] + (size_t)(l * 3 + 0) * DM, args.in[IN_LN_B] + (size_t)(l * 3 + 0) * DM, nullptr, HB, (float*)(ws + WS_STATS)); PH_END
         PH_BEGIN REP(3) {
-            {   pg8::Gemm g{HB, (const bf16*)(ws + WS_W_XQ) + (size_t)l * XW * DM, MTOK, XW, DM};
+            {   pg8::Gemm g{Y, (const bf16*)(ws + WS_W_XQ) + (size_t)l * XW * DM, MTOK, XW, DM};
                 pg8::RangeOrder S; S.init(MTOK, XW, 0, 128, F.bid);
-                pg8::EpiBf16<0> E{XQ, XW, nullptr, 0, 0, 1.f};
-                pg8::gemm_phase<pg8::EpiBf16<0>, pg8::RangeOrder, PG8_ALIGN, PG8_SP2>(F.lds + RING_OFF, g, S, E); }
+                pg8::EpiBf16Ln E{XQ, XW, RS(3 * l), cs + FO_XQ + l * XW, b2 + FO_XQ + l * XW};
+                pg8::gemm_phase<pg8::EpiBf16Ln, pg8::RangeOrder, PG8_ALIGN, PG8_SP2>(F.lds + RING_OFF, g, S, E); }
             {   pg8::Gemm g{(const bf16*)(ws + WS_MEMB), (const bf16*)(ws + WS_W_XKV) + (size_t)l * 2 * XW * DM, BATCH * NMEM, 2 * XW, DM};
                 pg8::RangeOrder S; S.init(BATCH * NMEM, 2 * XW, 128, 8, F.bid);
                 pg8::EpiBf16<0> E{(bf16*)(ws + WS_XKV) + (size_t)l * BATCH * NMEM * 2 * XW, 2 * XW, nullptr, 0, 0, 1.f};
@@ -1183,15 +1305,14 @@
         PH_BEGIN REP(4) {
             pg8::Gemm g{XO, (const bf16*)(ws + WS_W_XO) + (size_t)l * DM * XW, MTOK, DM, XW};
             pg8::StaticOrder S; S.init(MTOK, DM, F.G, F.bid);
-            pg8::EpiResLn E{Y, (const float*)(ws + WS_STATS), args.in[IN_LN_G] + (size_t)(l * 3 + 0) * DM, args.in[IN_LN_B] + (size_t)(l * 3 + 0) * DM, DM, DN_ALPHA};
-            pg8::gemm_phase<pg8::EpiResLn, pg8::StaticOrder, PG8_ALIGN, PG8_SP2>(F.lds + RING_OFF, g, S, E);
+            pg8::EpiResLn2 E{Y, RS(3 * l), LNG(3 * l), LNB(3 * l), DM, DN_ALPHA, RS(3 * l + 1)};
+            pg8::gemm_phase<pg8::EpiResLn2, pg8::StaticOrder, PG8_ALIGN, PG8_SP2>(F.lds + RING_OFF, g, S, E);
         } PH_END
-        PH_BEGIN REP(7) ln_phase(F, Y, args.in[IN_LN_G] + (size_t)(l * 3 + 1) * DM, args.in[IN_LN_B] + (size_t)(l * 3 + 1) * DM, nullptr, HB, (float*)(ws + WS_STATS)); PH_END
         PH_BEGIN REP(5) {
-            pg8::Gemm g{HB, (const bf16*)(ws + WS_W_UP) + (size_t)l * DFF2 * DM, MTOK, DFF2, DM};
+            pg8::Gemm g{Y, (const bf16*)(ws + WS_W_UP) + (size_t)l * DFF2 * DM, MTOK, DFF2, DM};
             pg8::StaticOrder S; S.init(MTOK, DFF2, F.G, F.bid);
-            pg8::EpiBf16<0> E{BIG, DFF2, nullptr, 0, 0, 1.f};
-            pg8::gemm_phase<pg8::EpiBf16<0>, pg8::StaticOrder, PG8_ALIGN, PG8_SP2>(F.lds + RING_OFF, g, S, E);
+            pg8::EpiBf16Ln E{BIG, DFF2, RS(3 * l + 1), cs + FO_UP + l * DFF2, b2 + FO_UP + l * DFF2};
+            pg8::gemm_phase<pg8::EpiBf16Ln, pg8::StaticOrder, PG8_ALIGN, PG8_SP2>(F.lds + RING_OFF, g, S, E);
         } PH_END
 #if (REPMASK >> 20) & 1
         PH_BEGIN {
@@ -1205,10 +1326,13 @@
         PH_BEGIN REP(6) {
             pg8::Gemm g{Gm, (const bf16*)(ws + WS_W_DOWN) + (size_t)l * DM * DFF, MTOK, DM, DFF};
             pg8::StaticOrder S; S.init(MTOK, DM, F.G, F.bid);
-            pg8::EpiResLn E{Y, (const float*)(ws + WS_STATS), args.in[IN_LN_G] + (size_t)(l * 3 + 1) * DM, args.in[IN_LN_B] + (size_t)(l * 3 + 1) * DM, DM, DN_ALPHA};
-            pg8::gemm_phase<pg8::EpiResLn, pg8::StaticOrder, PG8_ALIGN, PG8_SP2>(F.lds + RING_OFF, g, S, E);
+            pg8::EpiResLn2 E{Y, RS(3 * l + 1), LNG(3 * l + 1), LNB(3 * l + 1), DM, DN_ALPHA, RS(3 * l + 2)};
+            pg8::gemm_phase<pg8::EpiResLn2, pg8::StaticOrder, PG8_ALIGN, PG8_SP2>(F.lds + RING_OFF, g, S, E);
         } PH_END
-        PH_BEGIN REP(7) ln_phase(F, Y, args.in[IN_LN_G] + (size_t)(l * 3 + 2) * DM, args.in[IN_LN_B] + (size_t)(l * 3 + 2) * DM, l == 1 ? H32 : nullptr, HB, (float*)(ws + WS_STATS)); PH_END
+        if (l == 1) { PH_BEGIN REP(7) ln_phase(F, Y, LNG(5), LNB(5), H32); PH_END }
+#undef RS
+#undef LNG
+#undef LNB
 }
 __global__ void __launch_bounds__(NTHR, 2) mega_fwd(Args args) {
     extern __shared__ __attribute__((aligned(16))) unsigned char lds_raw[];
@@ -1228,6 +1352,9 @@
 
     PH_BEGIN REP(0) p0_prologue(F, args); PH_END
 
+#if (REPMASK >> 21) & 1
+    for (int e_ = 0; e_ < 40; ++e_) { PH_BEGIN PH_END }
+#endif
     layer_body<0>(F, args, bar, pc, lo, hi);
     layer_body<1>(F, args, bar, pc, lo, hi);
 }
```

New measurement: 14.07 ms. No clear change (-1.7%).
